# Kernel optimization log

Hardware: AMD Instinct MI355X
Metric: run time of the kernel (lower is better)

## Reference

```python
import math
import jax
import jax.numpy as jnp
from jax import lax
import numpy as np

D_MODEL = 2048
BATCH = 2
SEQ = 4096
DEPTH = 4

GRID_W = 64
CTX_LEN = 256
N_MIXERS = 3
EPS = 1e-6
ROPE_BASE = 10000.0
N_MOD = 6

DA_HEAD_DIM = 128
DA_HEADS = D_MODEL // (2 * DA_HEAD_DIM)
DA_WIDTH = 2 * DA_HEADS * DA_HEAD_DIM
DA_Q_BLOCK = 128

SG_CHUNK = 128
SG_GROUP_DIM = 128
SG_WIDTH = D_MODEL
SG_GROUPS = SG_WIDTH // SG_GROUP_DIM

RET_HEADS = D_MODEL // 256
RET_KEY_DIM = D_MODEL // RET_HEADS
RET_VAL_DIM = 2 * D_MODEL // RET_HEADS
RET_CHUNK = 128

FFN_HIDDEN = -((-8 * D_MODEL) // (3 * 256)) * 256


def rms_norm(x, gain=None):
    xf = x.astype(jnp.float32)
    y = (xf * lax.rsqrt(jnp.mean(xf * xf, axis=-1, keepdims=True) + EPS)).astype(x.dtype)
    return y if gain is None else y * gain


def modulate(h, shift, scale):
    return h * (1.0 + scale) + shift


def axial_rope_tables(n_tokens, head_dim, dtype):
    rows = n_tokens // GRID_W
    row = jnp.broadcast_to(jnp.arange(rows)[:, None], (rows, GRID_W)).reshape(-1).astype(jnp.float32)
    col = jnp.broadcast_to(jnp.arange(GRID_W)[None, :], (rows, GRID_W)).reshape(-1).astype(jnp.float32)
    n_freq = head_dim // 4
    inv_freq = ROPE_BASE ** (-jnp.arange(n_freq, dtype=jnp.float32) / n_freq)
    ang = jnp.concatenate([row[:, None] * inv_freq, col[:, None] * inv_freq], axis=-1)
    return jnp.cos(ang).astype(dtype), jnp.sin(ang).astype(dtype)


def apply_rope(x, cos, sin):
    shape = (x.shape[1],) + (1,) * (x.ndim - 3) + (cos.shape[-1],)
    cos = cos.reshape(shape)
    sin = sin.reshape(shape)
    x1, x2 = jnp.split(x, 2, axis=-1)
    return jnp.concatenate([x1 * cos - x2 * sin, x1 * sin + x2 * cos], axis=-1)


def swiglu(h, w_gate_up, w_down):
    a, g = jnp.split(h @ w_gate_up, 2, axis=-1)
    return (jax.nn.silu(a) * g) @ w_down


def diff_attn_core(q, k, v, lam, scale):
    s = jnp.einsum('bqhmd,bkhmd->bhmqk', q, k).astype(jnp.float32) * scale
    p = jax.nn.softmax(s, axis=-1)
    p_diff = p[:, :, 0] - lam * p[:, :, 1]
    return jnp.einsum('bhqk,bkhe->bqhe', p_diff.astype(v.dtype), v)


def diff_attention_mixer(hx, hc, w_qkv, w_o, lam_vecs, subln_g, lambda_init, cos, sin, need_ctx):
    def proj(h):
        b, n, _ = h.shape
        q, k, v = jnp.split(h @ w_qkv, 3, axis=-1)
        return (q.reshape(b, n, DA_HEADS, 2, DA_HEAD_DIM),
                k.reshape(b, n, DA_HEADS, 2, DA_HEAD_DIM),
                v.reshape(b, n, DA_HEADS, 2 * DA_HEAD_DIM))

    qx, kx, vx = proj(hx)
    qc, kc, vc = proj(hc)
    qx = apply_rope(qx, cos, sin)
    kx = apply_rope(kx, cos, sin)
    lv = lam_vecs.astype(jnp.float32)
    lam = jnp.exp(jnp.sum(lv[0] * lv[1])) - jnp.exp(jnp.sum(lv[2] * lv[3])) + lambda_init
    scale = DA_HEAD_DIM ** -0.5

    k_all = jnp.concatenate([kc, kx], axis=1)
    v_all = jnp.concatenate([vc, vx], axis=1)
    b, n = qx.shape[0], qx.shape[1]
    nb = n // DA_Q_BLOCK
    qb = qx.reshape(b, nb, DA_Q_BLOCK, DA_HEADS, 2, DA_HEAD_DIM).swapaxes(0, 1)
    ox = lax.map(lambda qq: diff_attn_core(qq, k_all, v_all, lam, scale), qb)
    ox = ox.swapaxes(0, 1).reshape(b, n, DA_HEADS, 2 * DA_HEAD_DIM)

    def finish(o):
        bb, nn = o.shape[0], o.shape[1]
        o = rms_norm(o, subln_g) * (1.0 - lambda_init)
        return o.reshape(bb, nn, DA_WIDTH) @ w_o

    yx = finish(ox)
    yc = finish(diff_attn_core(qc, kc, vc, lam, scale)) if need_ctx else None
    return yx, yc


def spatial_gating_mixer(h, w_in, v_gain, w_s, b_s, w_out):
    b, n, _ = h.shape
    z = jax.nn.gelu(h @ w_in, approximate=False)
    u, v = jnp.split(z, 2, axis=-1)
    v = rms_norm(v, v_gain)
    v = v.reshape(b, n // SG_CHUNK, SG_CHUNK, SG_GROUPS, SG_GROUP_DIM)
    v = jnp.einsum('gpq,bcqgd->bcpgd', w_s, v) + b_s.T[:, :, None]
    return (u * v.reshape(b, n, SG_WIDTH)) @ w_out


def retention_chunk_scan(q, k, v, log_gamma, state0):
    b, n, h, _ = q.shape
    dv = v.shape[-1]
    nc = n // RET_CHUNK

    def chunks(t):
        return t.reshape(b, nc, RET_CHUNK, h, t.shape[-1]).transpose(1, 0, 3, 2, 4)

    pos = jnp.arange(RET_CHUNK, dtype=jnp.float32)
    dist = pos[:, None] - pos[None, :]
    decay = jnp.where(dist >= 0, jnp.exp(log_gamma[:, None, None] * jnp.maximum(dist, 0.0)), 0.0)
    xi = jnp.exp(log_gamma[:, None] * (pos + 1.0))[..., None]
    zeta = jnp.exp(log_gamma[:, None] * (RET_CHUNK - 1.0 - pos))[..., None]
    g_chunk = jnp.exp(log_gamma * RET_CHUNK)[:, None, None]

    def step(s, qkv):
        qc, kc, vc = qkv
        scores = jnp.einsum('bhqd,bhkd->bhqk', qc, kc) * decay
        o = jnp.einsum('bhqk,bhke->bhqe', scores, vc) + jnp.einsum('bhqd,bhde->bhqe', qc, s) * xi
        s = g_chunk * s + jnp.einsum('bhkd,bhke->bhde', kc * zeta, vc)
        return s, o.astype(jnp.float32)

    s_final, o = lax.scan(step, state0, (chunks(q), chunks(k), chunks(v)))
    o = o.transpose(1, 0, 3, 2, 4).reshape(b, n, h, dv)
    return o, s_final


def retention_mixer(hx, hc, w_q, w_k, w_v, w_g, w_o, decay_param, cos, sin, need_ctx):
    log_gamma = -jnp.exp(decay_param.astype(jnp.float32))

    def proj(h):
        b, n, _ = h.shape
        q = (h @ w_q).reshape(b, n, RET_HEADS, RET_KEY_DIM)
        k = (h @ w_k).reshape(b, n, RET_HEADS, RET_KEY_DIM) * (RET_KEY_DIM ** -0.5)
        v = (h @ w_v).reshape(b, n, RET_HEADS, RET_VAL_DIM)
        return q, k, v

    qx, kx, vx = proj(hx)
    qx = apply_rope(qx, cos, sin)
    kx = apply_rope(kx, cos, sin)
    qc, kc, vc = proj(hc)
    s0 = jnp.zeros((hx.shape[0], RET_HEADS, RET_KEY_DIM, RET_VAL_DIM), jnp.float32)

    def flip(t):
        return jnp.flip(t, axis=1)

    oc_f, sc_f = retention_chunk_scan(qc, kc, vc, log_gamma[0], s0)
    oc_b, sc_b = retention_chunk_scan(flip(qc), flip(kc), flip(vc), log_gamma[1], s0)
    ox_f, _ = retention_chunk_scan(qx, kx, vx, log_gamma[0], sc_f)
    ox_b, _ = retention_chunk_scan(flip(qx), flip(kx), flip(vx), log_gamma[1], sc_b)

    def finish(o, h):
        b, n, _ = h.shape
        o = rms_norm(o).astype(h.dtype).reshape(b, n, RET_HEADS * RET_VAL_DIM)
        return (jax.nn.silu(h @ w_g) * o) @ w_o

    yx = finish(ox_f + flip(ox_b), hx)
    yc = finish(oc_f + flip(oc_b), hc) if need_ctx else None
    return yx, yc


def setup_inputs(seed: int = 0) -> dict:
    key = jax.random.key(seed)
    keys = iter(jax.random.split(key, 40))

    def nrm(shape, std=1.0):
        return jax.random.normal(next(keys), shape, jnp.float32) * std

    d = D_MODEL
    n_a, n_b, n_c = [len(range(kind, DEPTH, N_MIXERS)) for kind in range(N_MIXERS)]
    gamma = 1.0 - 2.0 ** (-5.0 - np.arange(RET_HEADS))
    decay0 = jnp.asarray(np.log(-np.log(gamma)), jnp.float32)
    ret_qk = RET_HEADS * RET_KEY_DIM
    ret_v = RET_HEADS * RET_VAL_DIM
    return {
        'x': nrm((BATCH, SEQ, d)),
        'c': nrm((BATCH, d)),
        'ctx': nrm((BATCH, CTX_LEN, d)),
        'c_ctx': nrm((d,)),
        'ada_w': nrm((DEPTH, d, N_MOD * d), 0.5 * d ** -0.5),
        'ada_b': nrm((DEPTH, N_MOD * d), 0.01),
        'norm_mix_g': 1.0 + nrm((DEPTH, d), 0.02),
        'norm_ffn_g': 1.0 + nrm((DEPTH, d), 0.02),
        'ffn_w_gate_up': nrm((DEPTH, d, 2 * FFN_HIDDEN), d ** -0.5),
        'ffn_w_down': nrm((DEPTH, FFN_HIDDEN, d), FFN_HIDDEN ** -0.5),
        'da_w_qkv': nrm((n_a, d, 3 * DA_WIDTH), d ** -0.5),
        'da_w_o': nrm((n_a, DA_WIDTH, d), DA_WIDTH ** -0.5),
        'da_lambda': nrm((n_a, 4, DA_HEAD_DIM), 0.1),
        'da_subln_g': 1.0 + nrm((n_a, 2 * DA_HEAD_DIM), 0.02),
        'sg_w_in': nrm((n_b, d, 2 * SG_WIDTH), d ** -0.5),
        'sg_v_g': 1.0 + nrm((n_b, SG_WIDTH), 0.02),
        'sg_w_s': nrm((n_b, SG_GROUPS, SG_CHUNK, SG_CHUNK), SG_CHUNK ** -0.5),
        'sg_b_s': 1.0 + nrm((n_b, SG_GROUPS, SG_CHUNK), 0.02),
        'sg_w_out': nrm((n_b, SG_WIDTH, d), SG_WIDTH ** -0.5),
        'ret_w_q': nrm((n_c, d, ret_qk), d ** -0.5),
        'ret_w_k': nrm((n_c, d, ret_qk), d ** -0.5),
        'ret_w_v': nrm((n_c, d, ret_v), d ** -0.5),
        'ret_w_g': nrm((n_c, d, ret_v), d ** -0.5),
        'ret_w_o': nrm((n_c, ret_v, d), ret_v ** -0.5),
        'ret_decay': decay0 + nrm((n_c, 2, RET_HEADS), 0.05),
        'final_norm_g': 1.0 + nrm((d,), 0.02),
    }


def reference(x, c, ctx, c_ctx, ada_w, ada_b, norm_mix_g, norm_ffn_g, ffn_w_gate_up, ffn_w_down,
              da_w_qkv, da_w_o, da_lambda, da_subln_g,
              sg_w_in, sg_v_g, sg_w_s, sg_b_s, sg_w_out,
              ret_w_q, ret_w_k, ret_w_v, ret_w_g, ret_w_o, ret_decay, final_norm_g):
    n_lat = x.shape[1]
    da_cos, da_sin = axial_rope_tables(n_lat, DA_HEAD_DIM, x.dtype)
    ret_cos, ret_sin = axial_rope_tables(n_lat, RET_KEY_DIM, x.dtype)
    silu_c = jax.nn.silu(c)
    silu_cc = jax.nn.silu(c_ctx)

    for i in range(DEPTH):
        last = i == DEPTH - 1
        kind = i % N_MIXERS
        j = i // N_MIXERS
        mod_x = (silu_c @ ada_w[i] + ada_b[i])[:, None, :]
        mod_c = silu_cc @ ada_w[i] + ada_b[i]
        sx1, cx1, gx1, sx2, cx2, gx2 = jnp.split(mod_x, N_MOD, axis=-1)
        sc1, cc1, gc1, sc2, cc2, gc2 = jnp.split(mod_c, N_MOD, axis=-1)

        hx = modulate(rms_norm(x, norm_mix_g[i]), sx1, cx1)
        hc = modulate(rms_norm(ctx, norm_mix_g[i]), sc1, cc1)
        if kind == 0:
            lambda_init = 0.8 - 0.6 * math.exp(-0.3 * i)
            yx, yc = diff_attention_mixer(hx, hc, da_w_qkv[j], da_w_o[j], da_lambda[j], da_subln_g[j],
                                          lambda_init, da_cos, da_sin, not last)
        elif kind == 1:
            yx = spatial_gating_mixer(hx, sg_w_in[j], sg_v_g[j], sg_w_s[j], sg_b_s[j], sg_w_out[j])
            yc = None if last else spatial_gating_mixer(hc, sg_w_in[j], sg_v_g[j], sg_w_s[j], sg_b_s[j], sg_w_out[j])
        else:
            yx, yc = retention_mixer(hx, hc, ret_w_q[j], ret_w_k[j], ret_w_v[j], ret_w_g[j], ret_w_o[j],
                                     ret_decay[j], ret_cos, ret_sin, not last)

        x = x + gx1 * yx
        x = x + gx2 * swiglu(modulate(rms_norm(x, norm_ffn_g[i]), sx2, cx2), ffn_w_gate_up[i], ffn_w_down[i])
        if not last:
            ctx = ctx + gc1 * yc
            ctx = ctx + gc2 * swiglu(modulate(rms_norm(ctx, norm_ffn_g[i]), sc2, cc2),
                                     ffn_w_gate_up[i], ffn_w_down[i])

    return rms_norm(x, final_norm_g)
```

## Files before the change

kernel.hip:

```cpp
#include <hip/hip_runtime.h>
#include <cstdio>
#include <cstdint>

constexpr int DM = 2048, NB = 2, SEQ = 4096, CTXL = 256, TB = SEQ + CTXL  , MALL = NB * TB  ;
constexpr int FFH = 5632, DEPTH = 4;
constexpr float EPSN = 1e-6f;

namespace pg8 {
#define PG8_LAS __attribute__((address_space(3)))
typedef unsigned short bf16_t;
typedef short bf16x8 __attribute__((ext_vector_type(8)));
typedef float f32x4 __attribute__((ext_vector_type(4)));
typedef unsigned u32x4 __attribute__((ext_vector_type(4)));
constexpr int BM = 256, BK = 64, HALF = 128, HTB = HALF * BK * 2  , STAGE_BYTES = 8 * HTB, NXCD = 8, WGM = 8;

__host__ __device__ __forceinline__ int lds_byte(int r, int c) { const int st = (r >> 4) * 2 + (c >> 5), rr = r & 15, cc = c & 31, ob = rr * 64 + cc * 2; return st * 1024 + (ob ^ (((ob >> 9) & 1) << 5)); }
__host__ __device__ __forceinline__ void stage_rc(int b, int& R, int& C) { const int st = b / 1024, sb = b % 1024, swz = sb ^ (((sb >> 9) & 1) << 5); R = (st >> 1) * 16 + swz / 64; C = (st & 1) * 32 + (swz % 64) / 2; }
__host__ __device__ __forceinline__ int perm32(int rho) { const int n = rho >> 4, i = rho & 15; return 8 * (i >> 2) + 4 * n + (i & 3); }

struct Unit { int pm, pn; };
struct Gemm { const bf16_t* A; const bf16_t* Bt; int M, N, K; };


struct Order {
    int nM, nN, nwg, G, c, skip;
    __device__ __forceinline__ void init(int nM_, int nN_, int G_, int c_, int skip_) { nM = nM_; nN = nN_; nwg = nM * nN; G = G_; c = c_; skip = skip_; }
    __device__ __forceinline__ bool next(int i, Unit& u) const {
        const long L = (long)i * G + c; if (L >= nwg) return false;
        int wgid = (int)L; { const int q = nwg / NXCD, r = nwg % NXCD, xcd = wgid % NXCD, off = wgid / NXCD; wgid = (xcd < r ? xcd * (q + 1) : r * (q + 1) + (xcd - r) * q) + off; }
        const int nig = WGM * nN, gid = wgid / nig, fm = gid * WGM, gsz = (nM - fm) < WGM ? (nM - fm) : WGM;
        int pm = fm + ((wgid % nig) % gsz); u.pn = (wgid % nig) / gsz;
        if (skip) pm = pm + 1 + (pm >= 16 ? 1 : 0);
        u.pm = pm; return true;
    }
    __device__ __forceinline__ void a_ready(const Unit&) const {}
    __device__ __forceinline__ void done(const Unit&) const {}
};

__device__ __forceinline__ unsigned cvt_pk_bf16(float lo, float hi) { unsigned r; asm volatile("v_cvt_pk_bf16_f32 %0, %1, %2" : "=v"(r) : "v"(lo), "v"(hi)); return r; }
typedef float f32x2 __attribute__((ext_vector_type(2)));
__device__ __forceinline__ f32x2 gelu_pk(f32x2 v) {
    const f32x2 av = __builtin_elementwise_abs(v), d = av * 0.2316418882f + 1.0f;
    f32x2 t; t.x = __builtin_amdgcn_rcpf(d.x); t.y = __builtin_amdgcn_rcpf(d.y);
    f32x2 q = t * 0.5307027145f + (-0.7265760135f); q = q * t + 0.7107068705f; q = q * t + (-0.142248368f); q = q * t + 0.127414796f; q = q * t;
    const f32x2 s = (v * v) * (-0.72134752044f);
    f32x2 e; e.x = __builtin_amdgcn_exp2f(s.x); e.y = __builtin_amdgcn_exp2f(s.y);
    const f32x2 m = v * (q * e), r = v - m;
    f32x2 o; o.x = v.x < 0.f ? m.x : r.x; o.y = v.y < 0.f ? m.y : r.y; return o;
}
__device__ __forceinline__ f32x4 gelu4(f32x4 v) { const f32x2 a = gelu_pk((f32x2){v[0], v[1]}), b = gelu_pk((f32x2){v[2], v[3]}); return (f32x4){a.x, a.y, b.x, b.y}; }
__device__ __forceinline__ float silu1(float x) { return x * __builtin_amdgcn_rcpf(1.0f + __builtin_amdgcn_exp2f(-1.4426950408889634f * x)); }
__device__ __forceinline__ f32x4 silu4(f32x4 v) { return (f32x4){silu1(v[0]), silu1(v[1]), silu1(v[2]), silu1(v[3])}; }
__device__ __forceinline__ u32x4 pack8(f32x4 a, f32x4 b) { u32x4 w; w.x = cvt_pk_bf16(a[0], a[1]); w.y = cvt_pk_bf16(a[2], a[3]); w.z = cvt_pk_bf16(b[0], b[1]); w.w = cvt_pk_bf16(b[2], b[3]); return w; }
__device__ __forceinline__ int cvec_of_panel(int pm) { return (pm % 17 == 0) ? 2 : pm / 17; }

struct EpiRes {
    static constexpr bool PERM = false, AFTER_DRAIN = false;
    float* X; const float* modl; int gofs;
    __device__ __forceinline__ void operator()(const f32x4 (&acc)[2][2][4][2], const Unit& u, int wr, int wc, int fr, int fq) const {
        const float* gate = modl + cvec_of_panel(u.pm) * 12288 + gofs;
        const int row0 = u.pm * BM + wr * 64 + fr, col0 = u.pn * BM + wc * 32 + 4 * fq;
        f32x4 gv[2][2];
#pragma unroll
        for (int bj = 0; bj < 2; ++bj)
#pragma unroll
            for (int n = 0; n < 2; ++n) gv[bj][n] = *(const f32x4*)(gate + col0 + bj * HALF + n * 16);
#pragma unroll
        for (int ai = 0; ai < 2; ++ai)
#pragma unroll
            for (int m = 0; m < 4; ++m) { float* rowp = X + (size_t)(row0 + ai * HALF + m * 16) * DM + col0;
#pragma unroll
                for (int bj = 0; bj < 2; ++bj)
#pragma unroll
                    for (int n = 0; n < 2; ++n) { f32x4* p = (f32x4*)(rowp + bj * HALF + n * 16); *p = *p + gv[bj][n] * acc[ai][bj][m][n]; } }
    }
};
struct EpiSwiglu {
    static constexpr bool PERM = true, AFTER_DRAIN = false;
    bf16_t* H;
    __device__ __forceinline__ void operator()(const f32x4 (&acc)[2][2][4][2], const Unit& u, int wr, int wc, int fr, int fq) const {
        const int row0 = u.pm * BM + wr * 64 + fr, col0 = u.pn * HALF + wc * 32 + 8 * fq;
#pragma unroll
        for (int ai = 0; ai < 2; ++ai)
#pragma unroll
            for (int m = 0; m < 4; ++m) { bf16_t* rowp = H + (size_t)(row0 + ai * HALF + m * 16) * FFH + col0;
                const f32x4 o0 = silu4(acc[ai][0][m][0]) * acc[ai][1][m][0], o1 = silu4(acc[ai][0][m][1]) * acc[ai][1][m][1];
                *(u32x4*)rowp = pack8(o0, o1); }
    }
};
struct EpiQkvDa {
    static constexpr bool PERM = true, AFTER_DRAIN = false;
    bf16_t *Q, *K, *V; const float *rc, *rs;
    __device__ __forceinline__ void operator()(const f32x4 (&acc)[2][2][4][2], const Unit& u, int wr, int wc, int fr, int fq) const {
        const int row0 = u.pm * BM + wr * 64 + fr;
        if (u.pn >= 16) {
            const int col0 = (u.pn - 16) * BM + wc * 32 + 8 * fq;
#pragma unroll
            for (int ai = 0; ai < 2; ++ai)
#pragma unroll
                for (int m = 0; m < 4; ++m) { bf16_t* rowp = V + (size_t)(row0 + ai * HALF + m * 16) * DM + col0;
#pragma unroll
                    for (int bj = 0; bj < 2; ++bj) *(u32x4*)(rowp + bj * HALF) = pack8(acc[ai][bj][m][0], acc[ai][bj][m][1]); }
        } else {
            bf16_t* dst = (u.pn < 8) ? Q : K; const int h = u.pn & 7;
            const bool lat = (u.pm % 17) != 0; const int tb = (u.pm / 17) * TB + CTXL;
            const int mp = wc >> 1, dd0 = (wc & 1) * 32 + 8 * fq, colb = h * 256 + mp * 128 + dd0;
#pragma unroll
            for (int ai = 0; ai < 2; ++ai)
#pragma unroll
                for (int m = 0; m < 4; ++m) { const int row = row0 + ai * HALF + m * 16;
                    f32x4 o1a = acc[ai][0][m][0], o1b = acc[ai][0][m][1], o2a = acc[ai][1][m][0], o2b = acc[ai][1][m][1];
                    if (lat) { const size_t to = (size_t)(row - tb) * 64 + dd0;
                        const f32x4 ca = *(const f32x4*)(rc + to), cb = *(const f32x4*)(rc + to + 4), sa = *(const f32x4*)(rs + to), sb = *(const f32x4*)(rs + to + 4);
                        const f32x4 x1a = o1a, x1b = o1b, x2a = o2a, x2b = o2b;
                        o1a = x1a * ca - x2a * sa; o2a = x1a * sa + x2a * ca; o1b = x1b * cb - x2b * sb; o2b = x1b * sb + x2b * cb; }
                    bf16_t* rowp = dst + (size_t)row * DM + colb;
                    *(u32x4*)rowp = pack8(o1a, o1b); *(u32x4*)(rowp + 64) = pack8(o2a, o2b); }
        }
    }
};
struct EpiSgIn {
    static constexpr bool PERM = true, AFTER_DRAIN = false;
    bf16_t *U, *V; float* VSS;
    __device__ __forceinline__ void operator()(const f32x4 (&acc)[2][2][4][2], const Unit& u, int wr, int wc, int fr, int fq) const {
        const int row0 = u.pm * BM + wr * 64 + fr; const bool isv = u.pn >= 8;
        bf16_t* dst = isv ? V : U; const int col0 = (u.pn & 7) * BM + wc * 32 + 8 * fq;
#pragma unroll
        for (int ai = 0; ai < 2; ++ai)
#pragma unroll
            for (int m = 0; m < 4; ++m) { const int row = row0 + ai * HALF + m * 16; bf16_t* rowp = dst + (size_t)row * DM + col0; float ss = 0.f;
#pragma unroll
                for (int bj = 0; bj < 2; ++bj) { const f32x4 v0 = gelu4(acc[ai][bj][m][0]), v1 = gelu4(acc[ai][bj][m][1]);
                    ss += (v0[0] * v0[0] + v0[1] * v0[1]) + (v0[2] * v0[2] + v0[3] * v0[3]) + (v1[0] * v1[0] + v1[1] * v1[1]) + (v1[2] * v1[2] + v1[3] * v1[3]);
                    *(u32x4*)(rowp + bj * HALF) = pack8(v0, v1); }
                if (isv) { ss += __shfl_xor(ss, 16); ss += __shfl_xor(ss, 32); if (fq == 0) VSS[(size_t)row * 32 + (u.pn - 8) * 4 + wc] = ss; } }
    }
};
struct EpiRet {
    static constexpr bool PERM = true, AFTER_DRAIN = false;
    bf16_t *Q, *K, *V, *Gt; const float *rc, *rs;
    __device__ __forceinline__ void operator()(const f32x4 (&acc)[2][2][4][2], const Unit& u, int wr, int wc, int fr, int fq) const {
        const int row0 = u.pm * BM + wr * 64 + fr;
        if (u.pn >= 16) {
            const bool isg = u.pn >= 32; bf16_t* dst = isg ? Gt : V; const int col0 = ((u.pn - 16) & 15) * BM + wc * 32 + 8 * fq;
#pragma unroll
            for (int ai = 0; ai < 2; ++ai)
#pragma unroll
                for (int m = 0; m < 4; ++m) { bf16_t* rowp = dst + (size_t)(row0 + ai * HALF + m * 16) * 4096 + col0;
#pragma unroll
                    for (int bj = 0; bj < 2; ++bj) { f32x4 v0 = acc[ai][bj][m][0], v1 = acc[ai][bj][m][1]; if (isg) { v0 = silu4(v0); v1 = silu4(v1); }
                        *(u32x4*)(rowp + bj * HALF) = pack8(v0, v1); } }
        } else {
            const bool isk = u.pn >= 8; bf16_t* dst = isk ? K : Q; const int h = u.pn & 7; const float sc = isk ? 0.0625f : 1.0f;
            const bool lat = (u.pm % 17) != 0; const int tb = (u.pm / 17) * TB + CTXL;
            const int p0 = wc * 32 + 8 * fq, colb = h * 256 + p0;
#pragma unroll
            for (int ai = 0; ai < 2; ++ai)
#pragma unroll
                for (int m = 0; m < 4; ++m) { const int row = row0 + ai * HALF + m * 16;
                    f32x4 o1a = acc[ai][0][m][0], o1b = acc[ai][0][m][1], o2a = acc[ai][1][m][0], o2b = acc[ai][1][m][1];
                    if (lat) { const size_t to = (size_t)(row - tb) * 128 + p0;
                        const f32x4 ca = *(const f32x4*)(rc + to), cb = *(const f32x4*)(rc + to + 4), sa = *(const f32x4*)(rs + to), sb = *(const f32x4*)(rs + to + 4);
                        const f32x4 x1a = o1a, x1b = o1b, x2a = o2a, x2b = o2b;
                        o1a = x1a * ca - x2a * sa; o2a = x1a * sa + x2a * ca; o1b = x1b * cb - x2b * sb; o2b = x1b * sb + x2b * cb; }
                    bf16_t* rowp = dst + (size_t)row * DM + colb;
                    *(u32x4*)rowp = pack8(o1a * sc, o1b * sc); *(u32x4*)(rowp + 128) = pack8(o2a * sc, o2b * sc); }
        }
    }
};

template <class Epi, class Sched, bool ALIGN_EPI = false, bool SP2 = false>
__device__ __forceinline__ void gemm_phase(const int tid, PG8_LAS unsigned char* lds, const Gemm g, const Sched& S, const Epi& E) {
    const int wid = __builtin_amdgcn_readfirstlane(tid >> 6), lane = tid & 63, wr = wid >> 2, wc = wid & 3, fr = lane & 15, fq = lane >> 4;
    const int K = g.K, nt = K / BK;
    unsigned voffA[2], voffB[2];
#pragma unroll
    for (int i = 0; i < 2; ++i) { int R, C; stage_rc(tid * 16 + i * 8192, R, C); const int Rb = Epi::PERM ? ((R & ~31) + perm32(R & 31)) : R;
        voffA[i] = (unsigned)(R * K + C) * 2u; voffB[i] = (unsigned)(Rb * K + C) * 2u; }
    const size_t kstep = (size_t)(BK * 2);
    const size_t hstep = (size_t)HALF * K * 2;
    const size_t tstep = 2 * hstep;
    const unsigned ldsw = (unsigned)wid * 1024u;
    const int aoff = lds_byte(wr * 64 + fr, fq * 8), boff = lds_byte(wc * 32 + fr, fq * 8);
#define PG8_SA(b, h) (((b) * 2 + (h)) * HTB)
#define PG8_SB(b, h) ((4 + (b) * 2 + (h)) * HTB)
#define PG8_STAGE(bufoff, gbase, voff) do { _Pragma("unroll") for (int _i = 0; _i < 2; ++_i) \
        __builtin_amdgcn_global_load_lds((const unsigned*)((const char*)(gbase) + (voff)[_i]), (PG8_LAS unsigned*)(lds + (bufoff) + ldsw + _i * 8192), 16, 0, 0); } while (0)
#define PG8_LDA(dst, b, h) do { _Pragma("unroll") for (int m = 0; m < 4; ++m) _Pragma("unroll") for (int k = 0; k < 2; ++k) dst[m][k] = *(const PG8_LAS bf16x8*)(lds + PG8_SA(b, h) + aoff + m * 2048 + k * 1024); } while (0)
#define PG8_LDB(dst, b, h) do { _Pragma("unroll") for (int n = 0; n < 2; ++n) _Pragma("unroll") for (int k = 0; k < 2; ++k) dst[n][k] = *(const PG8_LAS bf16x8*)(lds + PG8_SB(b, h) + boff + n * 2048 + k * 1024); } while (0)
#define PG8_MMA(ai, bj, At, Bt) do { __builtin_amdgcn_s_setprio(1); _Pragma("unroll") for (int m = 0; m < 4; ++m) _Pragma("unroll") for (int n = 0; n < 2; ++n) _Pragma("unroll") for (int k = 0; k < 2; ++k) \
        acc[ai][bj][m][n] = __builtin_amdgcn_mfma_f32_16x16x32_bf16(Bt[n][k], At[m][k], acc[ai][bj][m][n], 0, 0, 0); __builtin_amdgcn_s_setprio(0); } while (0)
#define PG8_WAIT_V(n) asm volatile("s_waitcnt vmcnt(" #n ")" ::: "memory")
#define PG8_WAIT_L(n) asm volatile("s_waitcnt lgkmcnt(" #n ")" ::: "memory")
#define PG8_BAR __builtin_amdgcn_s_barrier()
#define PG8_SCHED __builtin_amdgcn_sched_barrier(0)
    Unit cur, nxt; int ui = 0;
    if (!S.next(0, cur)) return;
    f32x4 acc[2][2][4][2];
#pragma unroll
    for (int a = 0; a < 2; ++a)
#pragma unroll
        for (int b = 0; b < 2; ++b)
#pragma unroll
            for (int m = 0; m < 4; ++m)
#pragma unroll
                for (int n = 0; n < 2; ++n) acc[a][b][m][n] = (f32x4){0.f, 0.f, 0.f, 0.f};
    bf16x8 At[4][2], B0[2][2], B1[2][2];
    const char* cA = (const char*)g.A + (size_t)cur.pm * tstep; const char* cB = (const char*)g.Bt + (size_t)cur.pn * tstep;
    S.a_ready(cur);
    if constexpr (SP2) {
        PG8_STAGE(PG8_SB(0, 0), cB, voffB); PG8_STAGE(PG8_SB(0, 1), cB + hstep, voffB); PG8_STAGE(PG8_SA(0, 0), cA, voffA); PG8_STAGE(PG8_SA(0, 1), cA + hstep, voffA);
        if (wr == 1) PG8_BAR;
        PG8_WAIT_V(2); PG8_BAR;
        PG8_STAGE(PG8_SB(1, 0), cB + kstep, voffB); PG8_STAGE(PG8_SA(1, 0), cA + kstep, voffA); PG8_STAGE(PG8_SB(1, 1), cB + hstep + kstep, voffB);
        PG8_WAIT_V(6); PG8_BAR;
    } else {
        PG8_STAGE(PG8_SB(0, 0), cB, voffB); PG8_STAGE(PG8_SA(0, 0), cA, voffA); PG8_STAGE(PG8_SB(0, 1), cB + hstep, voffB); PG8_STAGE(PG8_SA(0, 1), cA + hstep, voffA);
        if (wr == 1) PG8_BAR;
        PG8_WAIT_V(4); PG8_BAR;
        PG8_STAGE(PG8_SB(1, 0), cB + kstep, voffB); PG8_STAGE(PG8_SA(1, 0), cA + kstep, voffA); PG8_STAGE(PG8_SB(1, 1), cB + hstep + kstep, voffB);
        PG8_WAIT_V(6); PG8_BAR;
    }
    for (;;) {
        const bool has_next = S.next(ui + 1, nxt);
        const char* nA = has_next ? (const char*)g.A + (size_t)nxt.pm * tstep : cA; const char* nB = has_next ? (const char*)g.Bt + (size_t)nxt.pn * tstep : cB;
        for (int t = 0; t < nt; t += 2) {
            const bool last = (t == nt - 2);
            const char* a1 = cA + (size_t)(t + 1) * kstep;
            const char* a2 = last ? nA : cA + (size_t)(t + 2) * kstep; const char* b2 = last ? nB : cB + (size_t)(t + 2) * kstep;
            const char* a3 = a2 + kstep; const char* b3 = b2 + kstep;
            if (last && has_next) S.a_ready(nxt);
            if constexpr (SP2) {
            PG8_LDB(B0, 0, 0); PG8_LDB(B1, 0, 1); PG8_SCHED; PG8_LDA(At, 0, 0); PG8_STAGE(PG8_SA(1, 1), a1 + hstep, voffA);
            PG8_WAIT_V(8); PG8_WAIT_L(0); PG8_BAR; PG8_MMA(0, 0, At, B0); PG8_MMA(0, 1, At, B1); PG8_BAR; PG8_SCHED;
            PG8_LDA(At, 0, 1); PG8_STAGE(PG8_SB(0, 0), b2, voffB); PG8_STAGE(PG8_SB(0, 1), b2 + hstep, voffB); PG8_STAGE(PG8_SA(0, 0), a2, voffA);
            PG8_WAIT_V(8); PG8_WAIT_L(0); PG8_BAR; PG8_MMA(1, 0, At, B0); PG8_MMA(1, 1, At, B1); PG8_BAR; PG8_SCHED;
            PG8_LDB(B0, 1, 0); PG8_LDB(B1, 1, 1); PG8_SCHED; PG8_LDA(At, 1, 0); PG8_STAGE(PG8_SA(0, 1), a2 + hstep, voffA);
            PG8_WAIT_V(8); PG8_WAIT_L(0); PG8_BAR; PG8_MMA(0, 0, At, B0); PG8_MMA(0, 1, At, B1); PG8_BAR; PG8_SCHED;
            PG8_LDA(At, 1, 1); PG8_STAGE(PG8_SB(1, 0), b3, voffB); PG8_STAGE(PG8_SB(1, 1), b3 + hstep, voffB); PG8_STAGE(PG8_SA(1, 0), a3, voffA);
            PG8_WAIT_V(8); PG8_WAIT_L(0); PG8_BAR; PG8_MMA(1, 0, At, B0); PG8_MMA(1, 1, At, B1); PG8_BAR; PG8_SCHED;
            } else {
            PG8_LDB(B0, 0, 0); PG8_SCHED; PG8_LDA(At, 0, 0); PG8_STAGE(PG8_SA(1, 1), a1 + hstep, voffA);
            PG8_WAIT_L(8); PG8_BAR; PG8_WAIT_L(0); PG8_MMA(0, 0, At, B0); PG8_BAR; PG8_SCHED;
            PG8_LDB(B1, 0, 1); PG8_STAGE(PG8_SB(0, 0), b2, voffB);
            PG8_BAR; PG8_WAIT_L(0); PG8_MMA(0, 1, At, B1); PG8_BAR;
            PG8_LDA(At, 0, 1); PG8_STAGE(PG8_SA(0, 0), a2, voffA);
            PG8_BAR; PG8_WAIT_L(0); PG8_MMA(1, 0, At, B0); PG8_BAR; PG8_SCHED;
            PG8_STAGE(PG8_SB(0, 1), b2 + hstep, voffB);
            PG8_WAIT_V(6); PG8_BAR; PG8_MMA(1, 1, At, B1); PG8_BAR;
            PG8_LDB(B0, 1, 0); PG8_SCHED; PG8_LDA(At, 1, 0); PG8_STAGE(PG8_SA(0, 1), a2 + hstep, voffA);
            PG8_WAIT_L(8); PG8_BAR; PG8_WAIT_L(0); PG8_MMA(0, 0, At, B0); PG8_BAR; PG8_SCHED;
            PG8_LDB(B1, 1, 1); PG8_STAGE(PG8_SB(1, 0), b3, voffB);
            PG8_BAR; PG8_WAIT_L(0); PG8_MMA(0, 1, At, B1); PG8_BAR;
            PG8_LDA(At, 1, 1); PG8_STAGE(PG8_SA(1, 0), a3, voffA);
            PG8_BAR; PG8_WAIT_L(0); PG8_MMA(1, 0, At, B0); PG8_BAR; PG8_SCHED;
            PG8_STAGE(PG8_SB(1, 1), b3 + hstep, voffB);
            PG8_WAIT_V(6); PG8_BAR; PG8_MMA(1, 1, At, B1); PG8_BAR;
            }
        }
        if constexpr (ALIGN_EPI) { if (wr == 0) PG8_BAR; }
        if constexpr (!Epi::AFTER_DRAIN) { E(acc, cur, wr, wc, fr, fq); S.done(cur); }
        if (!has_next) break;
#pragma unroll
        for (int a = 0; a < 2; ++a)
#pragma unroll
            for (int b = 0; b < 2; ++b)
#pragma unroll
                for (int m = 0; m < 4; ++m)
#pragma unroll
                    for (int n = 0; n < 2; ++n) acc[a][b][m][n] = (f32x4){0.f, 0.f, 0.f, 0.f};
        cur = nxt; cA = nA; cB = nB; ++ui;
        if constexpr (ALIGN_EPI) { if (wr == 1) PG8_BAR; }
    }
    PG8_WAIT_V(0);
    if constexpr (!ALIGN_EPI) { if (wr == 0) PG8_BAR; }
    PG8_BAR;
    if constexpr (Epi::AFTER_DRAIN) { E.fused(acc, cur, wr, wc, fr, fq, lds, wid, lane); S.done(cur); }
#undef PG8_SA
#undef PG8_SB
#undef PG8_STAGE
#undef PG8_LDA
#undef PG8_LDB
#undef PG8_MMA
#undef PG8_WAIT_V
#undef PG8_WAIT_L
#undef PG8_BAR
#undef PG8_SCHED
}
}
namespace att {
typedef unsigned short bf16;
constexpr int   D = 128, NW = 8, QBLK = 32, KVBLK = 64;
constexpr float SCALE = 0.088388347648318440f;
constexpr float THR = 8.f;
#ifndef ATT_SDEPTH
#define ATT_SDEPTH 1
#endif
constexpr int SDEPTH = ATT_SDEPTH;
constexpr size_t SHM_V = KVBLK * D * 2, SHM_K = KVBLK * D * 2, SHM_ATTN = 2 * SHM_V + 2 * SHM_K + NW * 64 * 4;
using bf16x8 = __attribute__((ext_vector_type(8))) short;
using s16x4  = __attribute__((ext_vector_type(4))) short;
using f32x16 = __attribute__((ext_vector_type(16))) float;
using f32x8  = __attribute__((ext_vector_type(8))) float;
using u32x4  = __attribute__((ext_vector_type(4))) unsigned;
#define KSWZ(row, colB) ((row) * 256 + ((colB) ^ (((row) & 7) << 4)))
#define SBAR() __builtin_amdgcn_sched_barrier(0)
__device__ __forceinline__ int crow(int r, int hi) { return (r & 3) + 8 * (r >> 2) + 4 * hi; }
__device__ __forceinline__ unsigned cvtpk(float lo, float hi) {
  unsigned r; asm volatile("v_cvt_pk_bf16_f32 %0, %1, %2" : "=v"(r) : "v"(lo), "v"(hi)); return r;
}
__device__ __forceinline__ void partialSM(f32x16& p0, f32x16& p1, float& m_reg, float& mn, float& alpha) {
  constexpr float C = SCALE * 1.4426950408889634f;
  float pmax = p0[0]; for (int r = 1; r < 16; ++r) pmax = fmaxf(pmax, p0[r]); for (int r = 0; r < 16; ++r) pmax = fmaxf(pmax, p1[r]);
  { auto rr = __builtin_amdgcn_permlane32_swap(__float_as_uint(pmax), __float_as_uint(pmax), false, false);
    pmax = fmaxf(__uint_as_float(rr[0]), __uint_as_float(rr[1])); }
  if (__builtin_expect(__all(pmax - m_reg <= THR / SCALE), 1)) { mn = m_reg; alpha = 1.f; }
  else { mn = fmaxf(m_reg, pmax); alpha = __builtin_amdgcn_exp2f((m_reg - mn) * C); m_reg = mn; }
  float mnC = -mn * C;
  for (int r = 0; r < 16; ++r) p0[r] = fmaf(p0[r], C, mnC); for (int r = 0; r < 16; ++r) p1[r] = fmaf(p1[r], C, mnC);
  for (int r = 0; r < 16; ++r) p0[r] = __builtin_amdgcn_exp2f(p0[r]);
}
__device__ __forceinline__ void finishSM(f32x16& p0, f32x16& p1, float alpha, float& l_reg, bf16x8& pa0, bf16x8& pa1, bf16x8& pa2, bf16x8& pa3) {
  for (int r = 0; r < 16; ++r) p1[r] = __builtin_amdgcn_exp2f(p1[r]);
  float ps = 0; for (int r = 0; r < 16; ++r) ps += p0[r]; for (int r = 0; r < 16; ++r) ps += p1[r];
  { auto rr = __builtin_amdgcn_permlane32_swap(__float_as_uint(ps), __float_as_uint(ps), false, false);
    ps = __uint_as_float(rr[0]) + __uint_as_float(rr[1]); }
  l_reg = l_reg * alpha + ps;
#define PK4(P, BASE, OUT) do { unsigned a0 = cvtpk(P[BASE + 0], P[BASE + 1]), a1 = cvtpk(P[BASE + 2], P[BASE + 3]);   \
    unsigned b0 = cvtpk(P[BASE + 4], P[BASE + 5]), b1 = cvtpk(P[BASE + 6], P[BASE + 7]);                              \
    auto r0 = __builtin_amdgcn_permlane32_swap(a0, b0, false, false); auto r1 = __builtin_amdgcn_permlane32_swap(a1, b1, false, false); \
    u32x4 w = {r0[0], r1[0], r0[1], r1[1]}; OUT = *reinterpret_cast<bf16x8*>(&w); } while (0)
  PK4(p0, 0, pa0); PK4(p0, 8, pa1); PK4(p1, 0, pa2); PK4(p1, 8, pa3);
#undef PK4
}
__device__ __forceinline__ void qkt(f32x16& p0, f32x16& p1, const bf16* Ks, const bf16x8* qr, int r32, int hi) {
  p0 = f32x16{}; p1 = f32x16{};
  for (int d0 = 0; d0 < 8; ++d0) { int cb = (d0 * 16 + hi * 8) * 2;
    bf16x8 b0 = *reinterpret_cast<const bf16x8*>((const char*)Ks + KSWZ(r32, cb));
    bf16x8 b1 = *reinterpret_cast<const bf16x8*>((const char*)Ks + KSWZ(32 + r32, cb));
    p0 = __builtin_amdgcn_mfma_f32_32x32x16_bf16(b0, qr[d0], p0, 0, 0, 0);
    p1 = __builtin_amdgcn_mfma_f32_32x32x16_bf16(b1, qr[d0], p1, 0, 0, 0); }
}
__device__ __forceinline__ int v_st(int k, int c) { const int kk = (k & ~0xC) | ((k & 4) << 1) | ((k & 8) >> 1); return ((kk >> 3) * 4 + (c >> 5)) * 512 + ((kk & 7) * 32 + (c & 31)) * 2; }
__device__ __forceinline__ int v_rd_base(int lane) { return ((lane & 3) << 3) | (((lane >> 2) & 3) << 6) | (((lane >> 4) & 1) << 5) | (((lane >> 5) & 1) << 8); }
constexpr int v_rd_off(int d0, int ks, int half) { return d0 * 512 + ks * 4096 + half * 2048; }
template <int OFF> __device__ __forceinline__ s16x4 tr_read(int vb) {
  s16x4 r; asm volatile("ds_read_b64_tr_b16 %0, %1 offset:%2" : "=&v"(r) : "v"(vb), "i"(OFF) : "memory"); return r;
}
template <int D0> __device__ __forceinline__ void pv_one(f32x16& od, int vb, bf16x8 pa0, bf16x8 pa1, bf16x8 pa2, bf16x8 pa3) {
  const s16x4 l0 = tr_read<v_rd_off(D0, 0, 0)>(vb), h0 = tr_read<v_rd_off(D0, 0, 1)>(vb), l1 = tr_read<v_rd_off(D0, 1, 0)>(vb), h1 = tr_read<v_rd_off(D0, 1, 1)>(vb);
  const s16x4 l2 = tr_read<v_rd_off(D0, 2, 0)>(vb), h2 = tr_read<v_rd_off(D0, 2, 1)>(vb), l3 = tr_read<v_rd_off(D0, 3, 0)>(vb), h3 = tr_read<v_rd_off(D0, 3, 1)>(vb);
  asm volatile("s_waitcnt lgkmcnt(0)" ::: "memory"); SBAR();
#define PK(L, H) (bf16x8){L[0], L[1], L[2], L[3], H[0], H[1], H[2], H[3]}
  od = __builtin_amdgcn_mfma_f32_32x32x16_bf16(pa0, PK(l0, h0), od, 0, 0, 0);
  od = __builtin_amdgcn_mfma_f32_32x32x16_bf16(pa1, PK(l1, h1), od, 0, 0, 0);
  od = __builtin_amdgcn_mfma_f32_32x32x16_bf16(pa2, PK(l2, h2), od, 0, 0, 0);
  od = __builtin_amdgcn_mfma_f32_32x32x16_bf16(pa3, PK(l3, h3), od, 0, 0, 0);
#undef PK
}
__device__ __forceinline__ void pv_d0(f32x16* o, int vb, bf16x8 pa0, bf16x8 pa1, bf16x8 pa2, bf16x8 pa3) {
  pv_one<0>(o[0], vb, pa0, pa1, pa2, pa3); pv_one<1>(o[1], vb, pa0, pa1, pa2, pa3); pv_one<2>(o[2], vb, pa0, pa1, pa2, pa3); pv_one<3>(o[3], vb, pa0, pa1, pa2, pa3);
}

template <int LDQ, int LDK, int LDO>
__device__ __forceinline__ void attn_dense_body(const int tid, const bf16* __restrict__ Qb, const bf16* __restrict__ Kh, const bf16* __restrict__ Vh,
                                                float* __restrict__ Ob, int seq, char* lds) {

  const int wid = tid >> 6, lane = tid & 63, r32 = lane & 31, hi = lane >> 5;
  bf16* V_lds = (bf16*)lds; bf16* K_lds = (bf16*)(lds + 2 * SHM_V);
  float* ws = (float*)(lds + 2 * SHM_V + 2 * SHM_K) + wid * 64; float* li_l = ws; float* al_l = ws + 32;
  float m_reg = -1e30f, l_reg = 0; f32x16 o[4] = {}; bf16x8 qr[8];
  const bf16* Qw = Qb + (long)(wid * QBLK + r32) * LDQ + hi * 8;
#pragma unroll
  for (int d0 = 0; d0 < 8; ++d0) qr[d0] = *reinterpret_cast<const bf16x8*>(Qw + d0 * 16);
  const int sr = tid >> 4, sc = (tid & 15) * 8, vst0 = v_st(sr, sc), vst1 = v_st(32 + sr, sc);
  const int vb0 = (int)(uintptr_t)V_lds + v_rd_base(lane);
  struct { bf16x8 vs0, vs1, ks0, ks1; } sr_[SDEPTH];
#define SLOAD(i, k0) do { sr_[i].vs0 = (*reinterpret_cast<const bf16x8*>(&Vh[(long)((k0) + sr) * LDK + sc])); sr_[i].vs1 = (*reinterpret_cast<const bf16x8*>(&Vh[(long)((k0) + 32 + sr) * LDK + sc])); \
    sr_[i].ks0 = (*reinterpret_cast<const bf16x8*>(&Kh[(long)((k0) + sr) * LDK + sc])); sr_[i].ks1 = (*reinterpret_cast<const bf16x8*>(&Kh[(long)((k0) + 32 + sr) * LDK + sc])); } while (0)
#define SWRITE(b, i) do { *(bf16x8*)((char*)V_lds + (b) * SHM_V + vst0) = sr_[i].vs0;          \
    *(bf16x8*)((char*)V_lds + (b) * SHM_V + vst1) = sr_[i].vs1; int kc = sc * 2;               \
    *(bf16x8*)((char*)K_lds + (b) * SHM_K + KSWZ(sr, kc)) = sr_[i].ks0;                       \
    *(bf16x8*)((char*)K_lds + (b) * SHM_K + KSWZ(32 + sr, kc)) = sr_[i].ks1; } while (0)
#define SWAIT() do { if constexpr (SDEPTH == 2) asm volatile("s_waitcnt vmcnt(4)" ::: "memory"); else asm volatile("s_waitcnt vmcnt(0)" ::: "memory"); } while (0)
#define RESC(a) do { if (__any((a) < 1.f)) { if (hi == 0) al_l[r32] = (a); asm volatile("s_waitcnt lgkmcnt(0)" ::: "memory"); \
    for (int d = 0; d < 4; ++d) for (int r = 0; r < 16; ++r) o[d][r] *= al_l[crow(r, hi)]; } } while (0)
  f32x16 pA0, pA1, pB0, pB1; float mnA, mnB, alA, alB; bf16x8 pa0, pa1, pa2, pa3; const int NT = seq / KVBLK;
  constexpr int SE = 0, SO = SDEPTH - 1;
  SLOAD(SE, 0); asm volatile("s_waitcnt vmcnt(0)" ::: "memory"); SWRITE(0, SE); __syncthreads();
  qkt(pA0, pA1, K_lds, qr, r32, hi); partialSM(pA0, pA1, m_reg, mnA, alA);
  SLOAD(SO, KVBLK); if constexpr (SDEPTH == 2) { if (2 < NT) SLOAD(SE, 2 * KVBLK); }
  SWAIT(); SWRITE(1, SO); __syncthreads();
  for (int j = 1; j + 1 < NT; j += 2) {
    SBAR(); qkt(pB0, pB1, (bf16*)((char*)K_lds + SHM_K), qr, r32, hi);
    finishSM(pA0, pA1, alA, l_reg, pa0, pa1, pa2, pa3); SBAR();
    SLOAD(SO, (j + SDEPTH) * KVBLK); SBAR();
    pv_d0(o, vb0, pa0, pa1, pa2, pa3); partialSM(pB0, pB1, m_reg, mnB, alB);
    __syncthreads(); SWAIT(); SWRITE(0, SE);
    RESC(alB); __syncthreads();
    SBAR(); qkt(pA0, pA1, K_lds, qr, r32, hi);
    finishSM(pB0, pB1, alB, l_reg, pa0, pa1, pa2, pa3); SBAR();
    if (SDEPTH == 1 || j + 3 < NT) SLOAD(SE, (j + 1 + SDEPTH) * KVBLK); SBAR();
    pv_d0(o, vb0 + (int)SHM_V, pa0, pa1, pa2, pa3); partialSM(pA0, pA1, m_reg, mnA, alA);
    __syncthreads(); SWAIT(); SWRITE(1, SO);
    RESC(alA); __syncthreads();
  }
  SBAR(); qkt(pB0, pB1, (bf16*)((char*)K_lds + SHM_K), qr, r32, hi);
  finishSM(pA0, pA1, alA, l_reg, pa0, pa1, pa2, pa3); SBAR();
  pv_d0(o, vb0, pa0, pa1, pa2, pa3); partialSM(pB0, pB1, m_reg, mnB, alB);
  __syncthreads(); RESC(alB);
  finishSM(pB0, pB1, alB, l_reg, pa0, pa1, pa2, pa3); SBAR();
  pv_d0(o, vb0 + (int)SHM_V, pa0, pa1, pa2, pa3);
  if (hi == 0) li_l[r32] = l_reg; asm volatile("s_waitcnt lgkmcnt(0)" ::: "memory");
  float rli[16];
#pragma unroll
  for (int r = 0; r < 16; ++r) rli[r] = __builtin_amdgcn_rcpf(li_l[crow(r, hi)]);
  float* Ow = Ob + (long)(wid * QBLK) * LDO;
#pragma unroll
  for (int r = 0; r < 16; ++r) { int orow = crow(r, hi);
    for (int d0 = 0; d0 < 4; ++d0) Ow[(long)orow * LDO + d0 * 32 + r32] = o[d0][r] * rli[r]; }
#undef SLOAD
#undef SWRITE
#undef SWAIT
#undef RESC
}
}
#define GAS __attribute__((address_space(1)))
#define LAS __attribute__((address_space(3)))
typedef unsigned short bf16;
typedef unsigned v4u __attribute__((ext_vector_type(4)));
typedef unsigned v2u __attribute__((ext_vector_type(2)));
typedef float f32x4 __attribute__((ext_vector_type(4)));
typedef short bf16x8 __attribute__((ext_vector_type(8)));
typedef GAS unsigned gu32;
#define RLX_AGENT __ATOMIC_RELAXED, __HIP_MEMORY_SCOPE_AGENT
#define LDS_WAIT() asm volatile("s_waitcnt lgkmcnt(0)" ::: "memory")
#define VM_WAIT() asm volatile("s_waitcnt vmcnt(0)" ::: "memory")
__device__ __forceinline__ unsigned f2bf(float f) { unsigned u = __builtin_bit_cast(unsigned, f); return (u + 0x7fffu + ((u >> 16) & 1u)) >> 16; }
__device__ __forceinline__ unsigned pk2(float lo, float hi) { return f2bf(lo) | (f2bf(hi) << 16); }
__device__ __forceinline__ float bf_lo(unsigned w) { return __builtin_bit_cast(float, w << 16); }
__device__ __forceinline__ float bf_hi(unsigned w) { return __builtin_bit_cast(float, w & 0xffff0000u); }
__device__ __forceinline__ float wave_sum(float v) {
#pragma unroll
    for (int o = 1; o < 64; o <<= 1) v += __shfl_xor(v, o);
    return v;
}
__device__ __forceinline__ f32x4 mfma16(bf16x8 a, bf16x8 b, f32x4 c) { return __builtin_amdgcn_mfma_f32_16x16x32_bf16(a, b, c, 0, 0, 0); }

__device__ __forceinline__ const float* in_ptr(const LAS unsigned long long* TBL, int i) {
    const unsigned long long v = TBL[i]; const unsigned lo = __builtin_amdgcn_readfirstlane((unsigned)v), hi = __builtin_amdgcn_readfirstlane((unsigned)(v >> 32));
    return (const float*)(const GAS float*)(uintptr_t)(((unsigned long long)hi << 32) | lo);
}
#define INP(i) in_ptr(TBL, i)

#define XB_TMO      128
#define XB_XCNT(j)  (256  + 64 * (j))
#define XB_XSUB(j)  (1280 + 64 * (j))
#define XB_XGEN(j)  (2304 + 64 * (j))
#define XB_TOP      3328
#define XB_TOPGEN   3392
#define XCD_BAR_WORDS 3456
#define XB_SPIN_CAP (1u << 18)

__device__ __forceinline__ unsigned xb_ld(unsigned* p)              { return __hip_atomic_load(p, __ATOMIC_RELAXED, __HIP_MEMORY_SCOPE_AGENT); }
__device__ __forceinline__ unsigned xb_add(unsigned* p, unsigned v) { return __hip_atomic_fetch_add(p, v, __ATOMIC_RELAXED, __HIP_MEMORY_SCOPE_AGENT); }
__device__ __forceinline__ unsigned xb_xcc_id() { return (unsigned)__builtin_amdgcn_s_getreg((3 << 11) | 20) & 0xFu; }
#define XB_SPIN(cond, bar) do { unsigned _sp = 0; while (cond) { __builtin_amdgcn_s_sleep(1); \
    if ((++_sp & 255u) == 0u) { if (xb_ld(&(bar)[XB_TMO])) break; if (_sp > XB_SPIN_CAP) { atomicAdd(&(bar)[XB_TMO], 1u); break; } } } } while (0)

struct XcdBarrier {
    unsigned* bar; unsigned x;
    volatile LAS unsigned* st;
};

__device__ __forceinline__ XcdBarrier xcd_barrier_post(unsigned* bar, volatile LAS unsigned* st) {
    XcdBarrier b; b.bar = bar; b.x = xb_xcc_id(); b.st = st;
    if (threadIdx.x == 0) (void)xb_add(&bar[XB_XCNT(b.x)], 1u);
    return b;
}
__device__ __forceinline__ void xcd_barrier_complete(unsigned* bar, unsigned x, unsigned& nloc, unsigned& nx) {
    const unsigned G = gridDim.x * gridDim.y * gridDim.z;
    unsigned sum, cnt, mine, sp = 0u;
    for (;;) {
        sum = 0u; cnt = 0u; mine = 0u;
#pragma unroll
        for (unsigned j = 0; j < 16; ++j) { const unsigned c = xb_ld(&bar[XB_XCNT(j)]); sum += c; cnt += (c > 0u) ? 1u : 0u; mine = (j == x) ? c : mine; }
        if (sum == G) break;
        __builtin_amdgcn_s_sleep(1);
        if ((++sp & 255u) == 0u) { if (xb_ld(&bar[XB_TMO])) break; if (sp > XB_SPIN_CAP) { atomicAdd(&bar[XB_TMO], 1u); break; } }
    }
    nloc = mine > 0u ? mine : 1u; nx = cnt > 0u ? cnt : 1u;
}

__device__ __forceinline__ void xcd_barrier(const XcdBarrier& b) {
    asm volatile("s_waitcnt vmcnt(0)" ::: "memory");
    __syncthreads();
    if (threadIdx.x == 0) {
        unsigned* bar = b.bar;
        __builtin_amdgcn_s_waitcnt(0);
        unsigned nloc = b.st[0], nx = b.st[1];
        if (nloc == 0u) { xcd_barrier_complete(bar, b.x, nloc, nx); b.st[0] = nloc; b.st[1] = nx; }
        const unsigned old = xb_add(&bar[XB_XSUB(b.x)], 1u);
        const unsigned gen = old / nloc;
        if (old + 1u == (gen + 1u) * nloc) {
            __builtin_amdgcn_fence(__ATOMIC_RELEASE, "agent");
            asm volatile("s_waitcnt vmcnt(0)" ::: "memory");
            const unsigned og = xb_add(&bar[XB_TOP], 1u);
            const unsigned tg = og / nx;
            if (og + 1u == (tg + 1u) * nx) xb_add(&bar[XB_TOPGEN], 1u);
            else XB_SPIN(xb_ld(&bar[XB_TOPGEN]) == tg, bar);
            __builtin_amdgcn_fence(__ATOMIC_ACQUIRE, "agent");
            xb_add(&bar[XB_XGEN(b.x)], 1u);
            asm volatile("s_waitcnt vmcnt(0)" ::: "memory");
        } else {
            XB_SPIN(xb_ld(&bar[XB_XGEN(b.x)]) == gen, bar);
            __builtin_amdgcn_fence(__ATOMIC_ACQUIRE, "agent");
            asm volatile("s_waitcnt vmcnt(0)" ::: "memory");
        }
    }
    __syncthreads();
}
constexpr size_t MiB = 1u << 20;
constexpr size_t WS_CTL = 0, CTL_ZERO_BYTES = 1 * MiB;
constexpr size_t WS_MODP = 1 * MiB;
constexpr size_t WS_MOD = 6 * MiB;
constexpr size_t WS_RCDA = 7 * MiB, WS_RSDA = 8 * MiB;
constexpr size_t WS_RCRT = 9 * MiB, WS_RSRT = 11 * MiB;
constexpr size_t WS_VSS = 13 * MiB;
constexpr size_t WS_WQKV = 16 * MiB;
constexpr size_t WS_WODA = 64 * MiB;
constexpr size_t WS_WSGI = 80 * MiB, WS_WSGO = 96 * MiB;
constexpr size_t WS_WRET = 104 * MiB, WS_WRETO = 152 * MiB;
constexpr size_t WS_WGU = 168 * MiB;
constexpr size_t WS_WD = 344 * MiB;
constexpr size_t WS_X = 432 * MiB;
constexpr size_t WS_HN = 500 * MiB;
constexpr size_t WS_HID = 534 * MiB;
constexpr size_t WS_ACT = 628 * MiB;
constexpr size_t WS_END = 1172 * MiB;
constexpr size_t A34 = 34 * MiB;
constexpr int CW_BAR = 4096;

constexpr int LDS_BYTES = 147456, MISC_OFF = 139264;

struct Args { const float* in[26]; float* out; unsigned char* ws; int ph_lo, ph_hi; };
enum { I_X = 0, I_C, I_CTX, I_CCTX, I_ADAW, I_ADAB, I_NMG, I_NFG, I_WGU, I_WD, I_DAQKV, I_DAO, I_DALAM, I_DASUB, I_SGIN, I_SGVG, I_SGWS, I_SGBS, I_SGOUT,
       I_RQ, I_RK, I_RV, I_RG, I_RO, I_RDEC, I_FNG };

struct TJob { const float* W; bf16* WT; int K, N, kind, row_off; };
__device__ __forceinline__ int dest_row(int kind, int n0) {
    if (kind == 1) {
        if (n0 >= 4096) return n0;
        const int sec = n0 >> 11, r = n0 & 2047, h = r >> 8, m = (r >> 7) & 1, hf = (r >> 6) & 1;
        return sec * 2048 + h * 256 + hf * 128 + m * 64;
    }
    if (kind == 2) {
        if (n0 < FFH) return (n0 >> 7) * 256 + (n0 & 127);
        const int n1 = n0 - FFH; return (n1 >> 7) * 256 + 128 + (n1 & 127);
    }
    return n0;
}
__device__ __forceinline__ void transpose_item(const TJob& J, int item, LAS bf16* scr, int lane) {
    const int nblk = J.N >> 6, kb = item / nblk, nb = item - kb * nblk, k0 = kb << 6, n0 = nb << 6;
    const int drow = J.row_off + dest_row(J.kind, n0);
    const float* src = J.W + (size_t)(k0 + (lane >> 4)) * J.N + n0 + 4 * (lane & 15);
    f32x4 v[16];
#pragma unroll
    for (int i = 0; i < 16; ++i) v[i] = *(const f32x4*)(src + (size_t)(4 * i) * J.N);
#pragma unroll
    for (int i = 0; i < 16; ++i) { const int kk = (lane >> 4) + 4 * i; LAS unsigned* d = (LAS unsigned*)(scr + kk * 66 + 4 * (lane & 15));
        d[0] = pg8::cvt_pk_bf16(v[i].x, v[i].y); d[1] = pg8::cvt_pk_bf16(v[i].z, v[i].w); }
    LDS_WAIT();
    const int c = lane & 7;
#pragma unroll
    for (int j = 0; j < 8; ++j) { const int n = (lane >> 3) + 8 * j; const LAS bf16* s = scr + (8 * c) * 66 + n;
        v4u o; o.x = (unsigned)s[0] | ((unsigned)s[66] << 16); o.y = (unsigned)s[132] | ((unsigned)s[198] << 16);
        o.z = (unsigned)s[264] | ((unsigned)s[330] << 16); o.w = (unsigned)s[396] | ((unsigned)s[462] << 16);
        *(v4u*)(J.WT + (size_t)(drow + n) * J.K + k0 + 8 * c) = o; }
    LDS_WAIT();
}
__device__ __forceinline__ void gemv_item(const float* ada_w, float* MODP, const LAS float* SC, int it, int lane) {
    const int l = it / 384, rem = it - l * 384, ks = rem / 48, nc = rem - ks * 48;
    const float* Wp = ada_w + ((size_t)l * 2048 + ks * 256) * 12288 + nc * 256 + 4 * lane;
    f32x4 a0 = {0.f, 0.f, 0.f, 0.f}, a1 = a0, a2 = a0;
    for (int k = 0; k < 256; k += 16) {
        f32x4 w[16];
#pragma unroll
        for (int i = 0; i < 16; ++i) w[i] = *(const f32x4*)(Wp + (size_t)(k + i) * 12288);
#pragma unroll
        for (int i = 0; i < 16; ++i) { const int kk = ks * 256 + k + i; const float s0 = SC[kk], s1 = SC[2048 + kk], s2 = SC[4096 + kk];
            a0 += w[i] * s0; a1 += w[i] * s1; a2 += w[i] * s2; }
    }
    float* o = MODP + ((size_t)(ks * 4 + l) * 3) * 12288 + nc * 256 + 4 * lane;
    *(f32x4*)o = a0; *(f32x4*)(o + 12288) = a1; *(f32x4*)(o + 24576) = a2;
}

__device__ __forceinline__ void prologue_phase(const LAS unsigned long long* TBL, unsigned char* ws, LAS unsigned char* lds, int tid, int lane, int wave, int gw, int NGW) {
    LAS float* SC = (LAS float*)(lds + 69632);
    for (int idx = tid; idx < 3 * 2048; idx += 512) { const float cv = (idx < 4096) ? INP(I_C)[idx] : INP(I_CCTX)[idx - 4096]; SC[idx] = cv / (1.0f + __expf(-cv)); }
    __syncthreads();
    LAS bf16* scr = (LAS bf16*)(lds + wave * 8448);
    constexpr int N_GEMV = 4 * 8 * 48, N_T = 53248, N_XC = MALL, N_ROPE = SEQ, N_ALL = N_GEMV + N_T + N_XC + N_ROPE;
    for (int it = gw; it < N_ALL; it += NGW) {
        if (it < N_GEMV) { gemv_item(INP(I_ADAW), (float*)(ws + WS_MODP), SC, it, lane); continue; }
        int r = it - N_GEMV;
        if (r < N_T) {
            TJob J; bool found = false;
#define TJ(src_, dst_, K_, N_, kind_, ro_) { const int n_ = ((K_) >> 6) * ((N_) >> 6); if (!found) { if (r < n_) { J.W = (src_); J.WT = (bf16*)(dst_); J.K = (K_); J.N = (N_); J.kind = (kind_); J.row_off = (ro_); found = true; } else r -= n_; } }
            TJ(INP(I_WGU), ws + WS_WGU, 2048, 11264, 2, 0)
            TJ(INP(I_WGU) + (size_t)1 * 2048 * 11264, ws + WS_WGU + 44 * MiB, 2048, 11264, 2, 0)
            TJ(INP(I_WGU) + (size_t)2 * 2048 * 11264, ws + WS_WGU + 88 * MiB, 2048, 11264, 2, 0)
            TJ(INP(I_WGU) + (size_t)3 * 2048 * 11264, ws + WS_WGU + 132 * MiB, 2048, 11264, 2, 0)
            TJ(INP(I_WD), ws + WS_WD, 5632, 2048, 0, 0)
            TJ(INP(I_WD) + (size_t)1 * 5632 * 2048, ws + WS_WD + 22 * MiB, 5632, 2048, 0, 0)
            TJ(INP(I_WD) + (size_t)2 * 5632 * 2048, ws + WS_WD + 44 * MiB, 5632, 2048, 0, 0)
            TJ(INP(I_WD) + (size_t)3 * 5632 * 2048, ws + WS_WD + 66 * MiB, 5632, 2048, 0, 0)
            TJ(INP(I_DAQKV), ws + WS_WQKV, 2048, 6144, 1, 0)
            TJ(INP(I_DAQKV) + (size_t)2048 * 6144, ws + WS_WQKV + 24 * MiB, 2048, 6144, 1, 0)
            TJ(INP(I_DAO), ws + WS_WODA, 2048, 2048, 0, 0)
            TJ(INP(I_DAO) + (size_t)2048 * 2048, ws + WS_WODA + 8 * MiB, 2048, 2048, 0, 0)
            TJ(INP(I_SGIN), ws + WS_WSGI, 2048, 4096, 0, 0)
            TJ(INP(I_SGOUT), ws + WS_WSGO, 2048, 2048, 0, 0)
            TJ(INP(I_RQ), ws + WS_WRET, 2048, 2048, 0, 0)
            TJ(INP(I_RK), ws + WS_WRET, 2048, 2048, 0, 2048)
            TJ(INP(I_RV), ws + WS_WRET, 2048, 4096, 0, 4096)
            TJ(INP(I_RG), ws + WS_WRET, 2048, 4096, 0, 8192)
            TJ(INP(I_RO), ws + WS_WRETO, 4096, 2048, 0, 0)
#undef TJ
            if (found) transpose_item(J, r, scr, lane);
            continue;
        }
        r -= N_T;
        if (r < N_XC) {
            const int b = r / TB, i = r - b * TB;
            const float* src = (i < CTXL) ? INP(I_CTX) + (size_t)(b * CTXL + i) * DM : INP(I_X) + (size_t)(b * SEQ + i - CTXL) * DM;
            float* dst = (float*)(ws + WS_X) + (size_t)r * DM;
#pragma unroll
            for (int j = 0; j < 8; ++j) *(f32x4*)(dst + 256 * j + 4 * lane) = *(const f32x4*)(src + 256 * j + 4 * lane);
            continue;
        }
        r -= N_XC;
        {
            const float rowp = (float)(r >> 6), colp = (float)(r & 63);
            { const int f = lane & 31; const float inv = __builtin_amdgcn_exp2f(-(float)f * (13.287712379549449f / 32.0f)); const float ang = ((lane < 32) ? rowp : colp) * inv;
              const float rev = ang * 0.15915494309189535f, fr = rev - floorf(rev);
              ((float*)(ws + WS_RCDA))[(size_t)r * 64 + lane] = __builtin_amdgcn_cosf(fr); ((float*)(ws + WS_RSDA))[(size_t)r * 64 + lane] = __builtin_amdgcn_sinf(fr); }
#pragma unroll
            for (int q = 0; q < 2; ++q) { const int j = lane + 64 * q, f = j & 63; const float inv = __builtin_amdgcn_exp2f(-(float)f * (13.287712379549449f / 64.0f)); const float ang = ((j < 64) ? rowp : colp) * inv;
              const float rev = ang * 0.15915494309189535f, fr = rev - floorf(rev);
              ((float*)(ws + WS_RCRT))[(size_t)r * 128 + j] = __builtin_amdgcn_cosf(fr); ((float*)(ws + WS_RSRT))[(size_t)r * 128 + j] = __builtin_amdgcn_sinf(fr); }
        }
    }
    __syncthreads();
}
__device__ __forceinline__ void modreduce_phase(const LAS unsigned long long* TBL, unsigned char* ws, int gtid, int gthreads) {
    const float* MODP = (const float*)(ws + WS_MODP); float* MOD = (float*)(ws + WS_MOD);
    for (int idx = gtid; idx < 36864; idx += gthreads) {
        const int e = idx * 4, l = e / 36864, rem = e - l * 36864, j = rem / 12288, n = rem - j * 12288;
        f32x4 s = *(const f32x4*)(INP(I_ADAB) + l * 12288 + n);
#pragma unroll
        for (int ks = 0; ks < 8; ++ks) s += *(const f32x4*)(MODP + ((size_t)(ks * 4 + l) * 3 + j) * 12288 + n);
        *(f32x4*)(MOD + e) = s;
    }
}
__device__ __forceinline__ void norm_phase(LAS unsigned char* lds, int tid, int lane, int gw, int NGW, const float* X, bf16* HN, const float* gain, const float* modl, int sofs, int cofs, bool skipctx) {
    LAS float* A = (LAS float*)lds; LAS float* Bv = A + 3 * 2048;
    for (int idx = tid; idx < 3 * 2048; idx += 512) { const int j = idx >> 11, c = idx & 2047; A[idx] = gain[c] * (1.0f + modl[j * 12288 + cofs + c]); Bv[idx] = modl[j * 12288 + sofs + c]; }
    __syncthreads();
    for (int r = gw; r < MALL; r += NGW) {
        const int b = r / TB, i = r - b * TB, jv = (i < CTXL) ? 2 : b;
        if (skipctx && jv == 2) continue;
        const float* xr = X + (size_t)r * DM + 4 * lane;
        f32x4 v[8]; float ss = 0.f;
#pragma unroll
        for (int j = 0; j < 8; ++j) { v[j] = *(const f32x4*)(xr + 256 * j); ss += (v[j].x * v[j].x + v[j].y * v[j].y) + (v[j].z * v[j].z + v[j].w * v[j].w); }
        ss = wave_sum(ss); const float rstd = 1.0f / sqrtf(ss * (1.0f / 2048.0f) + EPSN);
        const LAS float* Aj = A + jv * 2048 + 4 * lane; const LAS float* Bj = Bv + jv * 2048 + 4 * lane;
        bf16* hr = HN + (size_t)r * DM + 4 * lane;
#pragma unroll
        for (int j = 0; j < 8; ++j) { const f32x4 aa = *(const LAS f32x4*)(Aj + 256 * j), bb = *(const LAS f32x4*)(Bj + 256 * j); const f32x4 h = v[j] * rstd * aa + bb;
            v2u o; o.x = pg8::cvt_pk_bf16(h.x, h.y); o.y = pg8::cvt_pk_bf16(h.z, h.w); *(v2u*)(hr + 256 * j) = o; }
    }
    __syncthreads();
}
__device__ __forceinline__ void final_norm_phase(int lane, int gw, int NGW, const float* X, float* out, const float* gain) {
    for (int r = gw; r < NB * SEQ; r += NGW) {
        const int b = r / SEQ, t = r - b * SEQ; const float* xr = X + (size_t)(b * TB + CTXL + t) * DM + 4 * lane;
        f32x4 v[8]; float ss = 0.f;
#pragma unroll
        for (int j = 0; j < 8; ++j) { v[j] = *(const f32x4*)(xr + 256 * j); ss += (v[j].x * v[j].x + v[j].y * v[j].y) + (v[j].z * v[j].z + v[j].w * v[j].w); }
        ss = wave_sum(ss); const float rstd = 1.0f / sqrtf(ss * (1.0f / 2048.0f) + EPSN);
        float* orow = out + (size_t)r * DM + 4 * lane;
#pragma unroll
        for (int j = 0; j < 8; ++j) *(f32x4*)(orow + 256 * j) = v[j] * rstd * *(const f32x4*)(gain + 256 * j + 4 * lane);
    }
}
__device__ __forceinline__ void da_attn_phase(char* ldsg, int tid, int vcu, int G, const bf16* Q, const bf16* K, const bf16* V, float* OF, bool need_ctx) {
    const int nlat = 1024, total = nlat + (need_ctx ? 64 : 0);
#pragma unroll 1
    for (int u = vcu; u < total; u += G) {
        int head, qb; if (u < nlat) { head = u >> 4; qb = 1 + (u & 15); } else { head = u - nlat; qb = 0; }
        const int b = head >> 5, h = (head >> 2) & 7, m = (head >> 1) & 1, vh = head & 1;
        const size_t rb = (size_t)b * TB;
        const bf16* Qb = Q + (rb + (size_t)qb * 256) * DM + h * 256 + m * 128;
        const bf16* Kh = K + rb * DM + h * 256 + m * 128;
        const bf16* Vh = V + rb * DM + h * 256 + vh * 128;
        float* Ob = OF + (rb + (size_t)qb * 256) * 4096 + (h * 2 + m) * 256 + vh * 128;
        att::attn_dense_body<DM, DM, 4096>(tid, Qb, Kh, Vh, Ob, qb == 0 ? CTXL : TB, ldsg);
        __syncthreads();
    }
}
__device__ __forceinline__ void da_combine_phase(int lane, int gw, int NGW, const float* OF, bf16* DAO, const float* lamv, const float* subg, float lambda_init, bool need_ctx) {
    float sa = lamv[lane] * lamv[128 + lane] + lamv[64 + lane] * lamv[192 + lane], sb = lamv[256 + lane] * lamv[384 + lane] + lamv[320 + lane] * lamv[448 + lane];
    sa = wave_sum(sa); sb = wave_sum(sb);
    const float lam = expf(sa) - expf(sb) + lambda_init, post = 1.0f - lambda_init;
    const f32x4 g4 = *(const f32x4*)(subg + 4 * lane) * post;
    for (int r = gw; r < MALL; r += NGW) {
        const int i = r % TB; if (!need_ctx && i < CTXL) continue;
        const float* orow = OF + (size_t)r * 4096 + 4 * lane; bf16* drow = DAO + (size_t)r * DM + 4 * lane;
#pragma unroll
        for (int h = 0; h < 8; ++h) {
            const f32x4 o1 = *(const f32x4*)(orow + h * 512), o2 = *(const f32x4*)(orow + h * 512 + 256); const f32x4 o = o1 - o2 * lam;
            float ss = (o.x * o.x + o.y * o.y) + (o.z * o.z + o.w * o.w); ss = wave_sum(ss);
            const float rstd = 1.0f / sqrtf(ss * (1.0f / 256.0f) + EPSN); const f32x4 y = o * rstd * g4;
            v2u w; w.x = pg8::cvt_pk_bf16(y.x, y.y); w.y = pg8::cvt_pk_bf16(y.z, y.w); *(v2u*)(drow + h * 256) = w;
        }
    }
}
__device__ __forceinline__ void sg_phase(LAS unsigned char* lds, int tid, int lane, int wave, int vcu, int G, const bf16* U, const bf16* V, const float* VSS,
                                         const float* w_s, const float* b_s, const float* v_gain, bf16* Gout) {
    LAS bf16* vL = (LAS bf16*)lds;
    LAS bf16* wL = (LAS bf16*)(lds + 33280);
    LAS float* rs = (LAS float*)(lds + 68096);
    const int l15 = lane & 15, l4 = lane >> 4;
    for (int unit = vcu; unit < 68 * 16; unit += G) {
        const int ci = unit >> 4, g = unit & 15, row0 = ci * 128;
        __syncthreads();
        if (tid < 128) { const float* p = VSS + (size_t)(row0 + tid) * 32; float s = 0.f;
#pragma unroll
            for (int k = 0; k < 32; ++k) s += p[k];
            rs[tid] = 1.0f / sqrtf(s * (1.0f / 2048.0f) + EPSN); }
        { const int q = tid >> 2, c0 = (tid & 3) * 32; const v4u* src = (const v4u*)(V + (size_t)(row0 + q) * DM + g * 128 + c0); LAS unsigned* d = (LAS unsigned*)(vL + q * 130 + c0);
#pragma unroll
          for (int k = 0; k < 4; ++k) { const v4u x = src[k]; d[4 * k] = x.x; d[4 * k + 1] = x.y; d[4 * k + 2] = x.z; d[4 * k + 3] = x.w; } }
        __syncthreads();
        { const int p = tid >> 2, q0 = (tid & 3) * 32; const float* src = w_s + ((size_t)g * 128 + p) * 128 + q0;
#pragma unroll
          for (int k = 0; k < 4; ++k) { const f32x4 a = *(const f32x4*)(src + 8 * k), b = *(const f32x4*)(src + 8 * k + 4); const LAS float* r8 = rs + q0 + 8 * k;
              const f32x4 ra = *(const LAS f32x4*)r8, rb = *(const LAS f32x4*)(r8 + 4);
              *(LAS v4u*)(wL + p * 136 + q0 + 8 * k) = pg8::pack8(a * ra, b * rb); } }
        __syncthreads();
        bf16x8 aF[4];
#pragma unroll
        for (int kk = 0; kk < 4; ++kk) { const LAS bf16* s = vL + (32 * kk + 8 * l4) * 130 + 16 * wave + l15;
#pragma unroll
            for (int jj = 0; jj < 8; ++jj) aF[kk][jj] = (short)s[jj * 130]; }
        f32x4 acc[8];
#pragma unroll
        for (int pt = 0; pt < 8; ++pt) { acc[pt] = (f32x4){0.f, 0.f, 0.f, 0.f};
#pragma unroll
            for (int kk = 0; kk < 4; ++kk) { const bf16x8 bF = *(const LAS bf16x8*)(wL + (16 * pt + l15) * 136 + 32 * kk + 8 * l4); acc[pt] = mfma16(aF[kk], bF, acc[pt]); } }
        const int col = g * 128 + 16 * wave + 4 * l4; const f32x4 gn = *(const f32x4*)(v_gain + col);
#pragma unroll
        for (int pt = 0; pt < 8; ++pt) { const int p = 16 * pt + l15; const float bs = b_s[g * 128 + p]; const size_t off = (size_t)(row0 + p) * DM + col;
            const v2u uu = *(const v2u*)(U + off); const f32x4 sv = gn * acc[pt] + bs;
            v2u o; o.x = pg8::cvt_pk_bf16(bf_lo(uu.x) * sv.x, bf_hi(uu.x) * sv.y); o.y = pg8::cvt_pk_bf16(bf_lo(uu.y) * sv.z, bf_hi(uu.y) * sv.w); *(v2u*)(Gout + off) = o; }
    }
    __syncthreads();
}
__device__ __forceinline__ void ret_intra_phase(LAS unsigned char* lds, int tid, int lane, int wave, int vcu, int G, const bf16* Q, const bf16* K, const bf16* V, float* OI, const float* decay) {
    LAS bf16* PL = (LAS bf16*)lds;
    LAS bf16* vL = (LAS bf16*)(lds + 34816);
    const int l15 = lane & 15, l4 = lane >> 4;
    for (int unit = vcu; unit < 68 * 8; unit += G) {
        const int bc = unit >> 3, h = unit & 7, row0 = bc * 128;
        const float lgf = -expf(decay[h]) * 1.4426950408889634f, lgb = -expf(decay[8 + h]) * 1.4426950408889634f;
        __syncthreads();
        { bf16x8 qF[8]; const bf16* qp = Q + (size_t)(row0 + 16 * wave + l15) * DM + h * 256 + 8 * l4;
#pragma unroll
          for (int kk = 0; kk < 8; ++kk) qF[kk] = *(const bf16x8*)(qp + 32 * kk);
          const int i = 16 * wave + l15;
#pragma unroll 2
          for (int jt = 0; jt < 8; ++jt) { const bf16* kp = K + (size_t)(row0 + 16 * jt + l15) * DM + h * 256 + 8 * l4; f32x4 acc = {0.f, 0.f, 0.f, 0.f};
#pragma unroll
              for (int kk = 0; kk < 8; ++kk) { const bf16x8 kF = *(const bf16x8*)(kp + 32 * kk); acc = mfma16(kF, qF[kk], acc); }
              float pv[4];
#pragma unroll
              for (int r = 0; r < 4; ++r) { const int j = 16 * jt + 4 * l4 + r; const int dd = i - j;
                  const float w = (dd > 0) ? __builtin_amdgcn_exp2f(lgf * (float)dd) : (dd < 0) ? __builtin_amdgcn_exp2f(lgb * (float)(-dd)) : 2.0f; pv[r] = acc[r] * w; }
              v2u o; o.x = pg8::cvt_pk_bf16(pv[0], pv[1]); o.y = pg8::cvt_pk_bf16(pv[2], pv[3]); *(LAS v2u*)(PL + i * 136 + 16 * jt + 4 * l4) = o; } }
        for (int ec = 0; ec < 4; ++ec) {
            __syncthreads();
            { const int q = tid >> 2, c0 = (tid & 3) * 32; const v4u* src = (const v4u*)(V + (size_t)(row0 + q) * 4096 + h * 512 + ec * 128 + c0); LAS unsigned* d = (LAS unsigned*)(vL + q * 130 + c0);
#pragma unroll
              for (int k = 0; k < 4; ++k) { const v4u x = src[k]; d[4 * k] = x.x; d[4 * k + 1] = x.y; d[4 * k + 2] = x.z; d[4 * k + 3] = x.w; } }
            __syncthreads();
            bf16x8 aF[4];
#pragma unroll
            for (int kk = 0; kk < 4; ++kk) { const LAS bf16* s = vL + (32 * kk + 8 * l4) * 130 + 16 * wave + l15;
#pragma unroll
                for (int jj = 0; jj < 8; ++jj) aF[kk][jj] = (short)s[jj * 130]; }
#pragma unroll
            for (int it = 0; it < 8; ++it) { f32x4 acc = {0.f, 0.f, 0.f, 0.f};
#pragma unroll
                for (int kk = 0; kk < 4; ++kk) { const bf16x8 bF = *(const LAS bf16x8*)(PL + (16 * it + l15) * 136 + 32 * kk + 8 * l4); acc = mfma16(aF[kk], bF, acc); }
                *(f32x4*)(OI + (size_t)(row0 + 16 * it + l15) * 4096 + h * 512 + ec * 128 + 16 * wave + 4 * l4) = acc; }
        }
    }
    __syncthreads();
}
__device__ __forceinline__ void ret_scan_phase(LAS unsigned char* lds, int tid, int lane, int wave, int vcu, int G, const bf16* Q, const bf16* K, const bf16* V, float* ORr, const float* decay) {
    LAS bf16* KL = (LAS bf16*)lds;
    LAS bf16* VL = (LAS bf16*)(lds + 67584);
    LAS bf16* SB = (LAS bf16*)(lds + 67584 + 8704);
    const int l15 = lane & 15, l4 = lane >> 4;
    for (int unit = vcu; unit < 256; unit += G) {
        const int b = unit >> 7, h = (unit >> 4) & 7, s = unit & 15;
#pragma unroll 1
        for (int dir = 0; dir < 2; ++dir) {
            const float lg2 = -expf(decay[dir * 8 + h]) * 1.4426950408889634f; const float gC = __builtin_amdgcn_exp2f(lg2 * 128.0f);
            f32x4 Sr[2][2];
#pragma unroll
            for (int a = 0; a < 2; ++a)
#pragma unroll
                for (int e = 0; e < 2; ++e) Sr[a][e] = (f32x4){0.f, 0.f, 0.f, 0.f};
#pragma unroll 1
            for (int step = 0; step < 34; ++step) {
                const int c = (dir == 0) ? step : (step < 2 ? 1 - step : 35 - step);
                const size_t row0 = (size_t)(b * 34 + c) * 128;
                __syncthreads();
#pragma unroll
                for (int a = 0; a < 2; ++a)
#pragma unroll
                    for (int e = 0; e < 2; ++e) { v2u o; o.x = pg8::cvt_pk_bf16(Sr[a][e][0], Sr[a][e][1]); o.y = pg8::cvt_pk_bf16(Sr[a][e][2], Sr[a][e][3]);
                        *(LAS v2u*)(SB + (16 * e + l15) * 264 + 16 * (2 * wave + a) + 4 * l4) = o; }
                { const int j = tid >> 2, c0 = (tid & 3) * 64; const v4u* src = (const v4u*)(K + (row0 + j) * DM + h * 256 + c0); LAS v4u* d = (LAS v4u*)(KL + j * 264 + c0);
#pragma unroll
                  for (int k = 0; k < 8; ++k) d[k] = src[k];
                  const float z = __builtin_amdgcn_exp2f(lg2 * (float)((dir == 0) ? (127 - j) : j));
                  const v4u x = *(const v4u*)(V + (row0 + j) * 4096 + h * 512 + s * 32 + (tid & 3) * 8); LAS unsigned* dv = (LAS unsigned*)(VL + j * 34 + (tid & 3) * 8);
                  dv[0] = pg8::cvt_pk_bf16(bf_lo(x.x) * z, bf_hi(x.x) * z); dv[1] = pg8::cvt_pk_bf16(bf_lo(x.y) * z, bf_hi(x.y) * z);
                  dv[2] = pg8::cvt_pk_bf16(bf_lo(x.z) * z, bf_hi(x.z) * z); dv[3] = pg8::cvt_pk_bf16(bf_lo(x.w) * z, bf_hi(x.w) * z); }
                __syncthreads();
                { bf16x8 qF[8]; const bf16* qp = Q + (row0 + 16 * wave + l15) * DM + h * 256 + 8 * l4;
#pragma unroll
                  for (int kk = 0; kk < 8; ++kk) qF[kk] = *(const bf16x8*)(qp + 32 * kk);
                  const int i = 16 * wave + l15; const float xi = __builtin_amdgcn_exp2f(lg2 * (float)((dir == 0) ? (i + 1) : (128 - i)));
#pragma unroll
                  for (int et = 0; et < 2; ++et) { f32x4 acc = {0.f, 0.f, 0.f, 0.f};
#pragma unroll
                      for (int kk = 0; kk < 8; ++kk) { const bf16x8 sF = *(const LAS bf16x8*)(SB + (16 * et + l15) * 264 + 32 * kk + 8 * l4); acc = mfma16(sF, qF[kk], acc); }
                      f32x4* op = (f32x4*)(ORr + (row0 + i) * 4096 + h * 512 + s * 32 + 16 * et + 4 * l4);
                      if (dir == 0) *op = acc * xi; else *op = *op + acc * xi; } }
#pragma unroll
                for (int a = 0; a < 2; ++a)
#pragma unroll
                    for (int e = 0; e < 2; ++e) Sr[a][e] = Sr[a][e] * gC;
#pragma unroll
                for (int kk = 0; kk < 4; ++kk) { bf16x8 kF[2], vF[2];
#pragma unroll
                    for (int a = 0; a < 2; ++a) { const LAS bf16* sp = KL + (32 * kk + 8 * l4) * 264 + 16 * (2 * wave + a) + l15;
#pragma unroll
                        for (int jj = 0; jj < 8; ++jj) kF[a][jj] = (short)sp[jj * 264]; }
#pragma unroll
                    for (int e = 0; e < 2; ++e) { const LAS bf16* sp = VL + (32 * kk + 8 * l4) * 34 + 16 * e + l15;
#pragma unroll
                        for (int jj = 0; jj < 8; ++jj) vF[e][jj] = (short)sp[jj * 34]; }
#pragma unroll
                    for (int a = 0; a < 2; ++a)
#pragma unroll
                        for (int e = 0; e < 2; ++e) Sr[a][e] = mfma16(kF[a], vF[e], Sr[a][e]); }
            }
        }
    }
    __syncthreads();
}
__device__ __forceinline__ void ret_gate_phase(int lane, int gw, int NGW, const float* OI, const float* ORr, const bf16* Gt, bf16* RO) {
    for (int r = gw; r < MALL; r += NGW) {
#pragma unroll
        for (int h = 0; h < 8; ++h) { const size_t off = (size_t)r * 4096 + h * 512 + 4 * lane;
            const f32x4 o0 = *(const f32x4*)(OI + off) + *(const f32x4*)(ORr + off), o1 = *(const f32x4*)(OI + off + 256) + *(const f32x4*)(ORr + off + 256);
            float ss = (o0.x * o0.x + o0.y * o0.y) + (o0.z * o0.z + o0.w * o0.w) + (o1.x * o1.x + o1.y * o1.y) + (o1.z * o1.z + o1.w * o1.w); ss = wave_sum(ss);
            const float rstd = 1.0f / sqrtf(ss * (1.0f / 512.0f) + EPSN);
            const v2u g0 = *(const v2u*)(Gt + off), g1 = *(const v2u*)(Gt + off + 256);
            v2u w0, w1; w0.x = pg8::cvt_pk_bf16(bf_lo(g0.x) * o0.x * rstd, bf_hi(g0.x) * o0.y * rstd); w0.y = pg8::cvt_pk_bf16(bf_lo(g0.y) * o0.z * rstd, bf_hi(g0.y) * o0.w * rstd);
            w1.x = pg8::cvt_pk_bf16(bf_lo(g1.x) * o1.x * rstd, bf_hi(g1.x) * o1.y * rstd); w1.y = pg8::cvt_pk_bf16(bf_lo(g1.y) * o1.z * rstd, bf_hi(g1.y) * o1.w * rstd);
            *(v2u*)(RO + off) = w0; *(v2u*)(RO + off + 256) = w1; }
    }
}
template <class Epi> __device__ __forceinline__ void run_gemm(int tid, LAS unsigned char* lds, int G, const bf16* A, const bf16* Bt, int N, int K, bool skipctx, const Epi& E) {
    pg8::Gemm g{A, Bt, MALL, N, K}; pg8::Order S; S.init(skipctx ? 32 : 34, N / 256, G, (int)blockIdx.x, skipctx ? 1 : 0);
    pg8::gemm_phase<Epi, pg8::Order, true, true>(tid, lds, g, S, E);
}
constexpr int N_PHASES = 2 + 8 * DEPTH + 1;

__global__ void __launch_bounds__(512, 2) fwd_kernel(Args args) {
    extern __shared__ __attribute__((aligned(16))) unsigned char lds_raw[];
    LAS unsigned char* lds = (LAS unsigned char*)lds_raw;
    volatile LAS unsigned* MISC = (volatile LAS unsigned*)(lds + MISC_OFF);
    const int tid0 = threadIdx.x;
    const int G = gridDim.x; const int bx = blockIdx.x; const int vcu = (G % 8 == 0) ? (bx % 8) * (G / 8) + bx / 8 : bx;
    const int NGW = G * 8;
    unsigned char* ws0 = args.ws;
    if (tid0 < 32) MISC[tid0] = 0u;
    LAS unsigned long long* TBL = (LAS unsigned long long*)(lds + MISC_OFF + 256);
    if (tid0 == 0) {
#define TB_ST(i) TBL[i] = (unsigned long long)(uintptr_t)args.in[i];
        TB_ST(0) TB_ST(1) TB_ST(2) TB_ST(3) TB_ST(4) TB_ST(5) TB_ST(6) TB_ST(7) TB_ST(8) TB_ST(9) TB_ST(10) TB_ST(11) TB_ST(12) TB_ST(13) TB_ST(14) TB_ST(15) TB_ST(16) TB_ST(17) TB_ST(18) TB_ST(19) TB_ST(20) TB_ST(21) TB_ST(22) TB_ST(23) TB_ST(24) TB_ST(25)
#undef TB_ST
    }
    __syncthreads();
    const int lo = args.ph_lo, hi = args.ph_hi;
    XcdBarrier bar; bar.bar = (unsigned*)(ws0 + WS_CTL) + CW_BAR; bar.x = 0; bar.st = nullptr;
    if (hi - lo > 1) bar = xcd_barrier_post((unsigned*)(ws0 + WS_CTL) + CW_BAR, MISC + 8);
#ifndef PHMASK
#define PHMASK 0xFFFFFFFFu
#endif
#define PH_BEGIN(k, kb) if (((PHMASK >> (kb)) & 1u) && lo <= (k) && (k) < hi) { int tid = tid0; asm volatile("" : "+v"(tid)); const int lane = tid & 63, wave = __builtin_amdgcn_readfirstlane(tid >> 6); const int gw = vcu * 8 + wave; \
    size_t zo = 0; asm volatile("" : "+s"(zo)); unsigned char* ws = ws0 + zo; float* X = (float*)(ws + WS_X); bf16* HN = (bf16*)(ws + WS_HN); bf16* HID = (bf16*)(ws + WS_HID); const float* MOD = (const float*)(ws + WS_MOD); unsigned char* act = ws + WS_ACT; const float* modl = MOD + (size_t)layer * 3 * 12288; (void)X; (void)HN; (void)HID; (void)act; (void)modl; (void)lane; (void)gw;
#define PH_END(k)   if ((k) + 1 < hi) xcd_barrier(bar); }

    int layer = 0;

    PH_BEGIN(0, 0) prologue_phase(TBL, ws, lds, tid, lane, wave, gw, NGW); PH_END(0)
    PH_BEGIN(1, 1) modreduce_phase(TBL, ws, vcu * 512 + tid, G * 512); PH_END(1)

#pragma unroll 1
    for (layer = 0; layer < DEPTH; ++layer) {
        const int kind = layer % 3, jj = layer / 3, pb = 2 + 8 * layer; const bool last = (layer == DEPTH - 1);
        PH_BEGIN(pb + 0, 2) norm_phase(lds, tid, lane, gw, NGW, X, HN, INP(I_NMG) + layer * DM, modl, 0, 2048, false); PH_END(pb + 0)
        size_t mixAoff, mixWoff; int mixK;
        if (kind == 0) {
#define DA_PTRS bf16 *Qd = (bf16*)act, *Kd = (bf16*)(act + A34), *Vd = (bf16*)(act + 2 * A34); float* OF = (float*)(act + 3 * A34); bf16* DAO = (bf16*)(act + 7 * A34); (void)Qd; (void)Kd; (void)Vd; (void)OF; (void)DAO;
            PH_BEGIN(pb + 1, 3) { DA_PTRS pg8::EpiQkvDa E{Qd, Kd, Vd, (const float*)(ws + WS_RCDA), (const float*)(ws + WS_RSDA)};
                run_gemm(tid, lds, G, HN, (const bf16*)(ws + WS_WQKV + (size_t)jj * 24 * MiB), 6144, 2048, false, E); } PH_END(pb + 1)
            PH_BEGIN(pb + 2, 4) { DA_PTRS da_attn_phase((char*)lds_raw, tid, vcu, G, Qd, Kd, Vd, OF, !last); } PH_END(pb + 2)
            PH_BEGIN(pb + 3, 5) { DA_PTRS da_combine_phase(lane, gw, NGW, OF, DAO, INP(I_DALAM) + jj * 512, INP(I_DASUB) + jj * 256, 0.8f - 0.6f * expf(-0.3f * (float)layer), !last); } PH_END(pb + 3)
            mixAoff = WS_ACT + 7 * A34; mixWoff = WS_WODA + (size_t)jj * 8 * MiB; mixK = 2048;
        } else if (kind == 1) {
#define SG_PTRS bf16 *Ud = (bf16*)act, *Vd = (bf16*)(act + A34), *Gd = (bf16*)(act + 2 * A34); float* VSS = (float*)(ws + WS_VSS); (void)Ud; (void)Vd; (void)Gd; (void)VSS;
            PH_BEGIN(pb + 1, 6) { SG_PTRS pg8::EpiSgIn E{Ud, Vd, VSS}; run_gemm(tid, lds, G, HN, (const bf16*)(ws + WS_WSGI), 4096, 2048, false, E); } PH_END(pb + 1)
            PH_BEGIN(pb + 2, 7) { SG_PTRS sg_phase(lds, tid, lane, wave, vcu, G, Ud, Vd, VSS, INP(I_SGWS), INP(I_SGBS), INP(I_SGVG), Gd); } PH_END(pb + 2)
            mixAoff = WS_ACT + 2 * A34; mixWoff = WS_WSGO; mixK = 2048;
        } else {
#define RT_PTRS bf16 *Qd = (bf16*)act, *Kd = (bf16*)(act + A34), *Vd = (bf16*)(act + 2 * A34), *Gt = (bf16*)(act + 4 * A34); float *OI = (float*)(act + 6 * A34), *ORr = (float*)(act + 10 * A34); bf16* RO = (bf16*)(act + 14 * A34); (void)Qd; (void)Kd; (void)Vd; (void)Gt; (void)OI; (void)ORr; (void)RO;
            PH_BEGIN(pb + 1, 8) { RT_PTRS pg8::EpiRet E{Qd, Kd, Vd, Gt, (const float*)(ws + WS_RCRT), (const float*)(ws + WS_RSRT)}; run_gemm(tid, lds, G, HN, (const bf16*)(ws + WS_WRET), 12288, 2048, false, E); } PH_END(pb + 1)
            PH_BEGIN(pb + 2, 9) { RT_PTRS ret_scan_phase(lds, tid, lane, wave, vcu, G, Qd, Kd, Vd, ORr, INP(I_RDEC));
                             ret_intra_phase(lds, tid, lane, wave, vcu, G, Qd, Kd, Vd, OI, INP(I_RDEC)); } PH_END(pb + 2)
            PH_BEGIN(pb + 3, 10) { RT_PTRS ret_gate_phase(lane, gw, NGW, OI, ORr, Gt, RO); } PH_END(pb + 3)
            mixAoff = WS_ACT + 14 * A34; mixWoff = WS_WRETO; mixK = 4096;
        }
        PH_BEGIN(pb + 4, 11) { pg8::EpiRes E{X, modl, 2 * 2048}; run_gemm(tid, lds, G, (const bf16*)(ws + mixAoff), (const bf16*)(ws + mixWoff), 2048, mixK, last, E); } PH_END(pb + 4)
        PH_BEGIN(pb + 5, 2) norm_phase(lds, tid, lane, gw, NGW, X, HN, INP(I_NFG) + layer * DM, modl, 3 * 2048, 4 * 2048, last); PH_END(pb + 5)
        PH_BEGIN(pb + 6, 12) { pg8::EpiSwiglu E{HID}; run_gemm(tid, lds, G, HN, (const bf16*)(ws + WS_WGU + (size_t)layer * 44 * MiB), 11264, 2048, last, E); } PH_END(pb + 6)
        PH_BEGIN(pb + 7, 13) { pg8::EpiRes E{X, modl, 5 * 2048}; run_gemm(tid, lds, G, HID, (const bf16*)(ws + WS_WD + (size_t)layer * 22 * MiB), 2048, FFH, last, E); } PH_END(pb + 7)
    }
    PH_BEGIN(N_PHASES - 1, 14) final_norm_phase(lane, gw, NGW, X, args.out, INP(I_FNG)); PH_END(N_PHASES - 1)
#undef PH_BEGIN
#undef PH_END
}

#ifndef ONE_LAUNCH
#define ONE_LAUNCH 1
#endif
extern "C" void kernel_launch(void* const* d_in, const int* in_sizes, int n_in, void* d_out, int out_size, void* d_ws, size_t ws_size, hipStream_t stream) {
    static int grid = 0;
    if (grid == 0) {
        if (n_in != 26 || out_size != NB * SEQ * DM || ws_size < WS_END) { fprintf(stderr, "kernel_launch: unexpected shapes (n_in %d, out %d, ws %zu < %zu)\n", n_in, out_size, ws_size, (size_t)WS_END); grid = -1; return; }
        int dev = 0, cus = 0;
        if (hipGetDevice(&dev) != hipSuccess || hipDeviceGetAttribute(&cus, hipDeviceAttributeMultiprocessorCount, dev) != hipSuccess) { grid = -1; return; }
        if (hipFuncSetAttribute((const void*)fwd_kernel, hipFuncAttributeMaxDynamicSharedMemorySize, LDS_BYTES) != hipSuccess) { fprintf(stderr, "kernel_launch: hipFuncSetAttribute failed\n"); grid = -1; return; }
        grid = cus;
    }
    if (grid < 0) return;
    (void)hipMemsetAsync((char*)d_ws + WS_CTL, 0, CTL_ZERO_BYTES, stream);
    Args a{};
    for (int i = 0; i < 26; ++i) a.in[i] = (const float*)d_in[i];
    a.out = (float*)d_out; a.ws = (unsigned char*)d_ws;
#if ONE_LAUNCH
    a.ph_lo = 0; a.ph_hi = N_PHASES;
    hipLaunchKernelGGL(fwd_kernel, dim3(grid), dim3(512), LDS_BYTES, stream, a);
#else
    for (int p = 0; p < N_PHASES; ++p) {
        if (p == 2 + 8 * 1 + 3) continue;
        a.ph_lo = p; a.ph_hi = p + 1;
        hipLaunchKernelGGL(fwd_kernel, dim3(grid), dim3(512), LDS_BYTES, stream, a);
    }
#endif
}
```

Measured before the change: 6.410 ms.

## Split-K context-row GEMM panels into slabs and restructure retention scan with separate directions

Context row panels (pm 0 and 17) of the residual GEMMs are no longer processed as ordinary tiles. They are split along K into slabs whose fp32 partials go to a new workspace region. The following norm phase reduces those partials, applies the gate and writes back into X. The aim is to balance the tail work units across CUs. The retention scan is reworked to prefetch with double buffering, use transpose LDS reads with swizzled layouts and write separate forward and backward outputs. LDS barriers become explicit waitcnt+barrier, the bf16 pack uses a builtin conversion, and debug repeat masks are added. The cost is more workspace, extra memory traffic for the slab partials, and more complex code.

```diff
diff --git a/kernel.hip b/kernel.hip
--- a/kernel.hip
+++ b/kernel.hip
@@ -18,26 +18,31 @@
 __host__ __device__ __forceinline__ void stage_rc(int b, int& R, int& C) { const int st = b / 1024, sb = b % 1024, swz = sb ^ (((sb >> 9) & 1) << 5); R = (st >> 1) * 16 + swz / 64; C = (st & 1) * 32 + (swz % 64) / 2; }
 __host__ __device__ __forceinline__ int perm32(int rho) { const int n = rho >> 4, i = rho & 15; return 8 * (i >> 2) + 4 * n + (i & 3); }
 
-struct Unit { int pm, pn; };
+struct Unit { int pm, pn, k0, nt, slab; };
 struct Gemm { const bf16_t* A; const bf16_t* Bt; int M, N, K; };
 
 
 struct Order {
-    int nM, nN, nwg, G, c, skip;
-    __device__ __forceinline__ void init(int nM_, int nN_, int G_, int c_, int skip_) { nM = nM_; nN = nN_; nwg = nM * nN; G = G_; c = c_; skip = skip_; }
+    int nM, nN, nwg, G, c, skip, ntk, S, snt;
+    __device__ __forceinline__ void init(int nM_, int nN_, int G_, int c_, int skip_, int ntk_, int S_, int snt_) { nM = nM_; nN = nN_; nwg = nM * nN; G = G_; c = c_; skip = skip_; ntk = ntk_; S = S_; snt = snt_; }
     __device__ __forceinline__ bool next(int i, Unit& u) const {
-        const long L = (long)i * G + c; if (L >= nwg) return false;
+        const long L = (long)i * G + c;
+        if (L >= nwg) {
+            const int s = (int)(L - nwg); if (s >= 2 * nN * S) return false;
+            const int cu = s / S, part = s - cu * S; u.pm = (cu >= nN) ? 17 : 0; u.pn = (cu >= nN) ? cu - nN : cu; u.k0 = part * snt; u.nt = snt; u.slab = part; return true;
+        }
         int wgid = (int)L; { const int q = nwg / NXCD, r = nwg % NXCD, xcd = wgid % NXCD, off = wgid / NXCD; wgid = (xcd < r ? xcd * (q + 1) : r * (q + 1) + (xcd - r) * q) + off; }
         const int nig = WGM * nN, gid = wgid / nig, fm = gid * WGM, gsz = (nM - fm) < WGM ? (nM - fm) : WGM;
         int pm = fm + ((wgid % nig) % gsz); u.pn = (wgid % nig) / gsz;
         if (skip) pm = pm + 1 + (pm >= 16 ? 1 : 0);
-        u.pm = pm; return true;
+        u.pm = pm; u.k0 = 0; u.nt = ntk; u.slab = -1; return true;
     }
     __device__ __forceinline__ void a_ready(const Unit&) const {}
     __device__ __forceinline__ void done(const Unit&) const {}
 };
 
-__device__ __forceinline__ unsigned cvt_pk_bf16(float lo, float hi) { unsigned r; asm volatile("v_cvt_pk_bf16_f32 %0, %1, %2" : "=v"(r) : "v"(lo), "v"(hi)); return r; }
+typedef float f32x2_t __attribute__((ext_vector_type(2))); typedef __bf16 bf16x2_t __attribute__((ext_vector_type(2)));
+__device__ __forceinline__ unsigned cvt_pk_bf16(float lo, float hi) { f32x2_t v = {lo, hi}; bf16x2_t b = __builtin_convertvector(v, bf16x2_t); return __builtin_bit_cast(unsigned, b); }
 typedef float f32x2 __attribute__((ext_vector_type(2)));
 __device__ __forceinline__ f32x2 gelu_pk(f32x2 v) {
     const f32x2 av = __builtin_elementwise_abs(v), d = av * 0.2316418882f + 1.0f;
@@ -56,15 +61,28 @@
 
 struct EpiRes {
     static constexpr bool PERM = false, AFTER_DRAIN = false;
-    float* X; const float* modl; int gofs;
+    float* X; const float* modl; int gofs; float* SL; float pscale;
     __device__ __forceinline__ void operator()(const f32x4 (&acc)[2][2][4][2], const Unit& u, int wr, int wc, int fr, int fq) const {
+        const int col0 = u.pn * BM + wc * 32 + 4 * fq;
+        if (u.slab >= 0) {
+            const int crow0 = (u.pm == 17 ? 256 : 0) + wr * 64 + fr; float* base = SL + ((size_t)u.slab * 512 + crow0) * DM + col0;
+#pragma unroll
+            for (int ai = 0; ai < 2; ++ai)
+#pragma unroll
+                for (int m = 0; m < 4; ++m) { float* rowp = base + (size_t)(ai * HALF + m * 16) * DM;
+#pragma unroll
+                    for (int bj = 0; bj < 2; ++bj)
+#pragma unroll
+                        for (int n = 0; n < 2; ++n) *(f32x4*)(rowp + bj * HALF + n * 16) = acc[ai][bj][m][n]; }
+            return;
+        }
         const float* gate = modl + cvec_of_panel(u.pm) * 12288 + gofs;
-        const int row0 = u.pm * BM + wr * 64 + fr, col0 = u.pn * BM + wc * 32 + 4 * fq;
+        const int row0 = u.pm * BM + wr * 64 + fr;
         f32x4 gv[2][2];
 #pragma unroll
         for (int bj = 0; bj < 2; ++bj)
 #pragma unroll
-            for (int n = 0; n < 2; ++n) gv[bj][n] = *(const f32x4*)(gate + col0 + bj * HALF + n * 16);
+            for (int n = 0; n < 2; ++n) gv[bj][n] = *(const f32x4*)(gate + col0 + bj * HALF + n * 16) * pscale;
 #pragma unroll
         for (int ai = 0; ai < 2; ++ai)
 #pragma unroll
@@ -172,7 +190,7 @@
 template <class Epi, class Sched, bool ALIGN_EPI = false, bool SP2 = false>
 __device__ __forceinline__ void gemm_phase(const int tid, PG8_LAS unsigned char* lds, const Gemm g, const Sched& S, const Epi& E) {
     const int wid = __builtin_amdgcn_readfirstlane(tid >> 6), lane = tid & 63, wr = wid >> 2, wc = wid & 3, fr = lane & 15, fq = lane >> 4;
-    const int K = g.K, nt = K / BK;
+    const int K = g.K;
     unsigned voffA[2], voffB[2];
 #pragma unroll
     for (int i = 0; i < 2; ++i) { int R, C; stage_rc(tid * 16 + i * 8192, R, C); const int Rb = Epi::PERM ? ((R & ~31) + perm32(R & 31)) : R;
@@ -206,7 +224,8 @@
 #pragma unroll
                 for (int n = 0; n < 2; ++n) acc[a][b][m][n] = (f32x4){0.f, 0.f, 0.f, 0.f};
     bf16x8 At[4][2], B0[2][2], B1[2][2];
-    const char* cA = (const char*)g.A + (size_t)cur.pm * tstep; const char* cB = (const char*)g.Bt + (size_t)cur.pn * tstep;
+    const char* cA = (const char*)g.A + (size_t)cur.pm * tstep + (size_t)cur.k0 * kstep; const char* cB = (const char*)g.Bt + (size_t)cur.pn * tstep + (size_t)cur.k0 * kstep;
+    int nt = cur.nt;
     S.a_ready(cur);
     if constexpr (SP2) {
         PG8_STAGE(PG8_SB(0, 0), cB, voffB); PG8_STAGE(PG8_SB(0, 1), cB + hstep, voffB); PG8_STAGE(PG8_SA(0, 0), cA, voffA); PG8_STAGE(PG8_SA(0, 1), cA + hstep, voffA);
@@ -223,7 +242,7 @@
     }
     for (;;) {
         const bool has_next = S.next(ui + 1, nxt);
-        const char* nA = has_next ? (const char*)g.A + (size_t)nxt.pm * tstep : cA; const char* nB = has_next ? (const char*)g.Bt + (size_t)nxt.pn * tstep : cB;
+        const char* nA = has_next ? (const char*)g.A + (size_t)nxt.pm * tstep + (size_t)nxt.k0 * kstep : cA; const char* nB = has_next ? (const char*)g.Bt + (size_t)nxt.pn * tstep + (size_t)nxt.k0 * kstep : cB;
         for (int t = 0; t < nt; t += 2) {
             const bool last = (t == nt - 2);
             const char* a1 = cA + (size_t)(t + 1) * kstep;
@@ -269,7 +288,7 @@
                 for (int m = 0; m < 4; ++m)
 #pragma unroll
                     for (int n = 0; n < 2; ++n) acc[a][b][m][n] = (f32x4){0.f, 0.f, 0.f, 0.f};
-        cur = nxt; cA = nA; cB = nB; ++ui;
+        cur = nxt; cA = nA; cB = nB; nt = nxt.nt; ++ui;
         if constexpr (ALIGN_EPI) { if (wr == 1) PG8_BAR; }
     }
     PG8_WAIT_V(0);
@@ -435,6 +454,7 @@
 typedef GAS unsigned gu32;
 #define RLX_AGENT __ATOMIC_RELAXED, __HIP_MEMORY_SCOPE_AGENT
 #define LDS_WAIT() asm volatile("s_waitcnt lgkmcnt(0)" ::: "memory")
+#define LDS_BARRIER() do { asm volatile("s_waitcnt lgkmcnt(0)" ::: "memory"); __builtin_amdgcn_s_barrier(); asm volatile("" ::: "memory"); } while (0)
 #define VM_WAIT() asm volatile("s_waitcnt vmcnt(0)" ::: "memory")
 __device__ __forceinline__ unsigned f2bf(float f) { unsigned u = __builtin_bit_cast(unsigned, f); return (u + 0x7fffu + ((u >> 16) & 1u)) >> 16; }
 __device__ __forceinline__ unsigned pk2(float lo, float hi) { return f2bf(lo) | (f2bf(hi) << 16); }
@@ -452,6 +472,11 @@
     return (const float*)(const GAS float*)(uintptr_t)(((unsigned long long)hi << 32) | lo);
 }
 #define INP(i) in_ptr(TBL, i)
+
+typedef short v4i16_t __attribute__((ext_vector_type(4)));
+__device__ __forceinline__ v4i16_t lds_tr(const LAS unsigned char* p) { return __builtin_amdgcn_ds_read_tr16_b64_v4i16((LAS v4i16_t*)p); }
+__device__ __forceinline__ bf16x8 cat8(v4i16_t lo, v4i16_t hi) { return __builtin_shufflevector(lo, hi, 0, 1, 2, 3, 4, 5, 6, 7); }
+__device__ __forceinline__ int imgb_off(int row, int ch) { return 256 * row + 16 * (ch ^ (((row & 3) << 2) | ((row >> 2) & 3))); }
 
 #define XB_TMO      128
 #define XB_XCNT(j)  (256  + 64 * (j))
@@ -537,7 +562,8 @@
 constexpr size_t WS_HN = 500 * MiB;
 constexpr size_t WS_HID = 534 * MiB;
 constexpr size_t WS_ACT = 628 * MiB;
-constexpr size_t WS_END = 1172 * MiB;
+constexpr size_t WS_SLAB = 1308 * MiB;
+constexpr size_t WS_END = 1352 * MiB;
 constexpr size_t A34 = 34 * MiB;
 constexpr int CW_BAR = 4096;
 
@@ -663,17 +689,26 @@
         *(f32x4*)(MOD + e) = s;
     }
 }
-__device__ __forceinline__ void norm_phase(LAS unsigned char* lds, int tid, int lane, int gw, int NGW, const float* X, bf16* HN, const float* gain, const float* modl, int sofs, int cofs, bool skipctx) {
+__device__ __forceinline__ void norm_phase(LAS unsigned char* lds, int tid, int lane, int gw, int NGW, float* X, bf16* HN, const float* gain, const float* modl, int sofs, int cofs, bool skipctx, const float* SL, int nslab, const float* sgate) {
     LAS float* A = (LAS float*)lds; LAS float* Bv = A + 3 * 2048;
     for (int idx = tid; idx < 3 * 2048; idx += 512) { const int j = idx >> 11, c = idx & 2047; A[idx] = gain[c] * (1.0f + modl[j * 12288 + cofs + c]); Bv[idx] = modl[j * 12288 + sofs + c]; }
     __syncthreads();
     for (int r = gw; r < MALL; r += NGW) {
         const int b = r / TB, i = r - b * TB, jv = (i < CTXL) ? 2 : b;
         if (skipctx && jv == 2) continue;
-        const float* xr = X + (size_t)r * DM + 4 * lane;
+        float* xr = X + (size_t)r * DM + 4 * lane;
         f32x4 v[8]; float ss = 0.f;
 #pragma unroll
-        for (int j = 0; j < 8; ++j) { v[j] = *(const f32x4*)(xr + 256 * j); ss += (v[j].x * v[j].x + v[j].y * v[j].y) + (v[j].z * v[j].z + v[j].w * v[j].w); }
+        for (int j = 0; j < 8; ++j) v[j] = *(const f32x4*)(xr + 256 * j);
+        if (jv == 2 && nslab > 0) {
+            const float* sl = SL + (size_t)(b * CTXL + i) * DM + 4 * lane;
+#pragma unroll
+            for (int j = 0; j < 8; ++j) { f32x4 t = {0.f, 0.f, 0.f, 0.f};
+                for (int s = 0; s < nslab; ++s) t += *(const f32x4*)(sl + (size_t)s * 512 * DM + 256 * j);
+                v[j] += t * *(const f32x4*)(sgate + 256 * j + 4 * lane); *(f32x4*)(xr + 256 * j) = v[j]; }
+        }
+#pragma unroll
+        for (int j = 0; j < 8; ++j) ss += (v[j].x * v[j].x + v[j].y * v[j].y) + (v[j].z * v[j].z + v[j].w * v[j].w);
         ss = wave_sum(ss); const float rstd = 1.0f / sqrtf(ss * (1.0f / 2048.0f) + EPSN);
         const LAS float* Aj = A + jv * 2048 + 4 * lane; const LAS float* Bj = Bv + jv * 2048 + 4 * lane;
         bf16* hr = HN + (size_t)r * DM + 4 * lane;
@@ -735,7 +770,7 @@
     const int l15 = lane & 15, l4 = lane >> 4;
     for (int unit = vcu; unit < 68 * 16; unit += G) {
         const int ci = unit >> 4, g = unit & 15, row0 = ci * 128;
-        __syncthreads();
+        LDS_BARRIER();
         if (tid < 128) { const float* p = VSS + (size_t)(row0 + tid) * 32; float s = 0.f;
 #pragma unroll
             for (int k = 0; k < 32; ++k) s += p[k];
@@ -743,13 +778,13 @@
         { const int q = tid >> 2, c0 = (tid & 3) * 32; const v4u* src = (const v4u*)(V + (size_t)(row0 + q) * DM + g * 128 + c0); LAS unsigned* d = (LAS unsigned*)(vL + q * 130 + c0);
 #pragma unroll
           for (int k = 0; k < 4; ++k) { const v4u x = src[k]; d[4 * k] = x.x; d[4 * k + 1] = x.y; d[4 * k + 2] = x.z; d[4 * k + 3] = x.w; } }
-        __syncthreads();
+        LDS_BARRIER();
         { const int p = tid >> 2, q0 = (tid & 3) * 32; const float* src = w_s + ((size_t)g * 128 + p) * 128 + q0;
 #pragma unroll
           for (int k = 0; k < 4; ++k) { const f32x4 a = *(const f32x4*)(src + 8 * k), b = *(const f32x4*)(src + 8 * k + 4); const LAS float* r8 = rs + q0 + 8 * k;
               const f32x4 ra = *(const LAS f32x4*)r8, rb = *(const LAS f32x4*)(r8 + 4);
               *(LAS v4u*)(wL + p * 136 + q0 + 8 * k) = pg8::pack8(a * ra, b * rb); } }
-        __syncthreads();
+        LDS_BARRIER();
         bf16x8 aF[4];
 #pragma unroll
         for (int kk = 0; kk < 4; ++kk) { const LAS bf16* s = vL + (32 * kk + 8 * l4) * 130 + 16 * wave + l15;
@@ -775,7 +810,7 @@
     for (int unit = vcu; unit < 68 * 8; unit += G) {
         const int bc = unit >> 3, h = unit & 7, row0 = bc * 128;
         const float lgf = -expf(decay[h]) * 1.4426950408889634f, lgb = -expf(decay[8 + h]) * 1.4426950408889634f;
-        __syncthreads();
+        LDS_BARRIER();
         { bf16x8 qF[8]; const bf16* qp = Q + (size_t)(row0 + 16 * wave + l15) * DM + h * 256 + 8 * l4;
 #pragma unroll
           for (int kk = 0; kk < 8; ++kk) qF[kk] = *(const bf16x8*)(qp + 32 * kk);
@@ -790,11 +825,11 @@
                   const float w = (dd > 0) ? __builtin_amdgcn_exp2f(lgf * (float)dd) : (dd < 0) ? __builtin_amdgcn_exp2f(lgb * (float)(-dd)) : 2.0f; pv[r] = acc[r] * w; }
               v2u o; o.x = pg8::cvt_pk_bf16(pv[0], pv[1]); o.y = pg8::cvt_pk_bf16(pv[2], pv[3]); *(LAS v2u*)(PL + i * 136 + 16 * jt + 4 * l4) = o; } }
         for (int ec = 0; ec < 4; ++ec) {
-            __syncthreads();
+            LDS_BARRIER();
             { const int q = tid >> 2, c0 = (tid & 3) * 32; const v4u* src = (const v4u*)(V + (size_t)(row0 + q) * 4096 + h * 512 + ec * 128 + c0); LAS unsigned* d = (LAS unsigned*)(vL + q * 130 + c0);
 #pragma unroll
               for (int k = 0; k < 4; ++k) { const v4u x = src[k]; d[4 * k] = x.x; d[4 * k + 1] = x.y; d[4 * k + 2] = x.z; d[4 * k + 3] = x.w; } }
-            __syncthreads();
+            LDS_BARRIER();
             bf16x8 aF[4];
 #pragma unroll
             for (int kk = 0; kk < 4; ++kk) { const LAS bf16* s = vL + (32 * kk + 8 * l4) * 130 + 16 * wave + l15;
@@ -809,77 +844,81 @@
     }
     __syncthreads();
 }
-__device__ __forceinline__ void ret_scan_phase(LAS unsigned char* lds, int tid, int lane, int wave, int vcu, int G, const bf16* Q, const bf16* K, const bf16* V, float* ORr, const float* decay) {
-    LAS bf16* KL = (LAS bf16*)lds;
-    LAS bf16* VL = (LAS bf16*)(lds + 67584);
-    LAS bf16* SB = (LAS bf16*)(lds + 67584 + 8704);
+__device__ __forceinline__ int ret_chunk_of(int dir, int step) { return (dir == 0) ? step : (step < 2 ? 1 - step : 35 - step); }
+#define RCH(dir_, step_) (probe ? ((step_) & 1) : ret_chunk_of((dir_), (step_)))
+struct RsRegs { bf16x8 q[8]; };
+__device__ __forceinline__ void ret_scan_phase(LAS unsigned char* lds, int tid, int lane, int wave, int vcu, int G, const bf16* Q, const bf16* K, const bf16* V, float* ORf, float* ORb, const float* decay, const int probe = 0) {
+    LAS unsigned char* KL = lds;
+    LAS unsigned char* VL = lds + 65536;
+    LAS bf16* SB = (LAS bf16*)(lds + 65536 + 9216);
     const int l15 = lane & 15, l4 = lane >> 4;
+    const int tj = tid >> 2, tc = tid & 3, ti = 16 * wave + l15;
+    const int tq = l15 >> 2, tp = l15 & 3;
+    int klw[8];
+#pragma unroll
+    for (int k = 0; k < 8; ++k) klw[k] = (tc >> 1) * 32768 + imgb_off(tj, (tc & 1) * 8 + k);
+    int klr[2][2], vlr[2][2];
+#pragma unroll
+    for (int a = 0; a < 2; ++a)
+#pragma unroll
+        for (int t = 0; t < 2; ++t) { const int dt = 2 * wave + a;
+            klr[a][t] = (dt >> 3) * 32768 + imgb_off(8 * l4 + 4 * t + tq, 2 * (dt & 7) + (tp >> 1)) + 8 * (tp & 1);
+            vlr[a][t] = (8 * l4 + 4 * t + tq) * 72 + (16 * a + 4 * tp) * 2; }
     for (int unit = vcu; unit < 256; unit += G) {
         const int b = unit >> 7, h = (unit >> 4) & 7, s = unit & 15;
 #pragma unroll 1
         for (int dir = 0; dir < 2; ++dir) {
             const float lg2 = -expf(decay[dir * 8 + h]) * 1.4426950408889634f; const float gC = __builtin_amdgcn_exp2f(lg2 * 128.0f);
+            const float zeta = __builtin_amdgcn_exp2f(lg2 * (float)((dir == 0) ? (127 - tj) : tj));
+            const float xi = __builtin_amdgcn_exp2f(lg2 * (float)((dir == 0) ? (ti + 1) : (128 - ti)));
             f32x4 Sr[2][2];
 #pragma unroll
             for (int a = 0; a < 2; ++a)
 #pragma unroll
                 for (int e = 0; e < 2; ++e) Sr[a][e] = (f32x4){0.f, 0.f, 0.f, 0.f};
+            RsRegs RA, RB; v4u pk[8], pv;
+            float* ORd = (dir == 0) ? ORf : ORb;
+#define RS_LOAD(R_, step_) do { const size_t r0_ = (size_t)(b * 34 + RCH(dir, (step_))) * 128; \
+                const v4u* ks_ = (const v4u*)(K + (r0_ + tj) * DM + h * 256 + tc * 64); _Pragma("unroll") for (int k_ = 0; k_ < 8; ++k_) pk[k_] = ks_[k_]; \
+                pv = *(const v4u*)(V + (r0_ + tj) * 4096 + h * 512 + s * 32 + tc * 8); \
+                const bf16* qp_ = Q + (r0_ + ti) * DM + h * 256 + 8 * l4; _Pragma("unroll") for (int k_ = 0; k_ < 8; ++k_) R_.q[k_] = *(const bf16x8*)(qp_ + 32 * k_); } while (0)
+#define RS_STEP(C_, N_, step_) do { \
+                const size_t row0 = (size_t)(b * 34 + RCH(dir, (step_))) * 128; \
+                LDS_BARRIER(); \
+                _Pragma("unroll") for (int a = 0; a < 2; ++a) _Pragma("unroll") for (int e = 0; e < 2; ++e) { v2u o; o.x = pg8::cvt_pk_bf16(Sr[a][e][0], Sr[a][e][1]); o.y = pg8::cvt_pk_bf16(Sr[a][e][2], Sr[a][e][3]); \
+                        *(LAS v2u*)(SB + (16 * e + l15) * 264 + 16 * (2 * wave + a) + 4 * l4) = o; } \
+                { _Pragma("unroll") for (int k = 0; k < 8; ++k) *(LAS v4u*)(KL + klw[k]) = pk[k]; \
+                  LAS v2u* dv = (LAS v2u*)(VL + tj * 72 + tc * 16); v2u w0, w1; \
+                  w0.x = pg8::cvt_pk_bf16(bf_lo(pv.x) * zeta, bf_hi(pv.x) * zeta); w0.y = pg8::cvt_pk_bf16(bf_lo(pv.y) * zeta, bf_hi(pv.y) * zeta); \
+                  w1.x = pg8::cvt_pk_bf16(bf_lo(pv.z) * zeta, bf_hi(pv.z) * zeta); w1.y = pg8::cvt_pk_bf16(bf_lo(pv.w) * zeta, bf_hi(pv.w) * zeta); dv[0] = w0; dv[1] = w1; } \
+                if ((step_) + 1 < 34 && probe < 2) RS_LOAD(N_, (step_) + 1); \
+                LDS_BARRIER(); \
+                { f32x4 ac0 = {0.f, 0.f, 0.f, 0.f}, ac1 = ac0; \
+                  _Pragma("unroll") for (int kh = 0; kh < 2; ++kh) { bf16x8 sF[2][4]; \
+                    _Pragma("unroll") for (int et = 0; et < 2; ++et) _Pragma("unroll") for (int kk = 0; kk < 4; ++kk) sF[et][kk] = *(const LAS bf16x8*)(SB + (16 * et + l15) * 264 + 32 * (4 * kh + kk) + 8 * l4); \
+                    _Pragma("unroll") for (int kk = 0; kk < 4; ++kk) { ac0 = mfma16(sF[0][kk], C_.q[4 * kh + kk], ac0); ac1 = mfma16(sF[1][kk], C_.q[4 * kh + kk], ac1); } } \
+                  float* op = ORd + (row0 + ti) * 4096 + h * 512 + s * 32 + 4 * l4; \
+                  *(f32x4*)op = ac0 * xi; *(f32x4*)(op + 16) = ac1 * xi; } \
+                _Pragma("unroll") for (int a = 0; a < 2; ++a) _Pragma("unroll") for (int e = 0; e < 2; ++e) Sr[a][e] = Sr[a][e] * gC; \
+                _Pragma("unroll") for (int kk = 0; kk < 4; ++kk) { bf16x8 kF[2], vF[2]; \
+                    _Pragma("unroll") for (int a = 0; a < 2; ++a) kF[a] = cat8(lds_tr(KL + klr[a][0] + 8192 * kk), lds_tr(KL + klr[a][1] + 8192 * kk)); \
+                    _Pragma("unroll") for (int e = 0; e < 2; ++e) vF[e] = cat8(lds_tr(VL + vlr[e][0] + 2304 * kk), lds_tr(VL + vlr[e][1] + 2304 * kk)); \
+                  _Pragma("unroll") for (int a = 0; a < 2; ++a) _Pragma("unroll") for (int e = 0; e < 2; ++e) Sr[a][e] = mfma16(kF[a], vF[e], Sr[a][e]); } \
+            } while (0)
+            RS_LOAD(RA, 0); if (probe >= 2) { RS_LOAD(RB, 1); }
 #pragma unroll 1
-            for (int step = 0; step < 34; ++step) {
-                const int c = (dir == 0) ? step : (step < 2 ? 1 - step : 35 - step);
-                const size_t row0 = (size_t)(b * 34 + c) * 128;
-                __syncthreads();
-#pragma unroll
-                for (int a = 0; a < 2; ++a)
-#pragma unroll
-                    for (int e = 0; e < 2; ++e) { v2u o; o.x = pg8::cvt_pk_bf16(Sr[a][e][0], Sr[a][e][1]); o.y = pg8::cvt_pk_bf16(Sr[a][e][2], Sr[a][e][3]);
-                        *(LAS v2u*)(SB + (16 * e + l15) * 264 + 16 * (2 * wave + a) + 4 * l4) = o; }
-                { const int j = tid >> 2, c0 = (tid & 3) * 64; const v4u* src = (const v4u*)(K + (row0 + j) * DM + h * 256 + c0); LAS v4u* d = (LAS v4u*)(KL + j * 264 + c0);
-#pragma unroll
-                  for (int k = 0; k < 8; ++k) d[k] = src[k];
-                  const float z = __builtin_amdgcn_exp2f(lg2 * (float)((dir == 0) ? (127 - j) : j));
-                  const v4u x = *(const v4u*)(V + (row0 + j) * 4096 + h * 512 + s * 32 + (tid & 3) * 8); LAS unsigned* dv = (LAS unsigned*)(VL + j * 34 + (tid & 3) * 8);
-                  dv[0] = pg8::cvt_pk_bf16(bf_lo(x.x) * z, bf_hi(x.x) * z); dv[1] = pg8::cvt_pk_bf16(bf_lo(x.y) * z, bf_hi(x.y) * z);
-                  dv[2] = pg8::cvt_pk_bf16(bf_lo(x.z) * z, bf_hi(x.z) * z); dv[3] = pg8::cvt_pk_bf16(bf_lo(x.w) * z, bf_hi(x.w) * z); }
-                __syncthreads();
-                { bf16x8 qF[8]; const bf16* qp = Q + (row0 + 16 * wave + l15) * DM + h * 256 + 8 * l4;
-#pragma unroll
-                  for (int kk = 0; kk < 8; ++kk) qF[kk] = *(const bf16x8*)(qp + 32 * kk);
-                  const int i = 16 * wave + l15; const float xi = __builtin_amdgcn_exp2f(lg2 * (float)((dir == 0) ? (i + 1) : (128 - i)));
-#pragma unroll
-                  for (int et = 0; et < 2; ++et) { f32x4 acc = {0.f, 0.f, 0.f, 0.f};
-#pragma unroll
-                      for (int kk = 0; kk < 8; ++kk) { const bf16x8 sF = *(const LAS bf16x8*)(SB + (16 * et + l15) * 264 + 32 * kk + 8 * l4); acc = mfma16(sF, qF[kk], acc); }
-                      f32x4* op = (f32x4*)(ORr + (row0 + i) * 4096 + h * 512 + s * 32 + 16 * et + 4 * l4);
-                      if (dir == 0) *op = acc * xi; else *op = *op + acc * xi; } }
-#pragma unroll
-                for (int a = 0; a < 2; ++a)
-#pragma unroll
-                    for (int e = 0; e < 2; ++e) Sr[a][e] = Sr[a][e] * gC;
-#pragma unroll
-                for (int kk = 0; kk < 4; ++kk) { bf16x8 kF[2], vF[2];
-#pragma unroll
-                    for (int a = 0; a < 2; ++a) { const LAS bf16* sp = KL + (32 * kk + 8 * l4) * 264 + 16 * (2 * wave + a) + l15;
-#pragma unroll
-                        for (int jj = 0; jj < 8; ++jj) kF[a][jj] = (short)sp[jj * 264]; }
-#pragma unroll
-                    for (int e = 0; e < 2; ++e) { const LAS bf16* sp = VL + (32 * kk + 8 * l4) * 34 + 16 * e + l15;
-#pragma unroll
-                        for (int jj = 0; jj < 8; ++jj) vF[e][jj] = (short)sp[jj * 34]; }
-#pragma unroll
-                    for (int a = 0; a < 2; ++a)
-#pragma unroll
-                        for (int e = 0; e < 2; ++e) Sr[a][e] = mfma16(kF[a], vF[e], Sr[a][e]); }
-            }
+            for (int step = 0; step < 34; step += 2) { RS_STEP(RA, RB, step); RS_STEP(RB, RA, step + 1); }
+#undef RS_STEP
+#undef RS_LOAD
         }
     }
     __syncthreads();
 }
-__device__ __forceinline__ void ret_gate_phase(int lane, int gw, int NGW, const float* OI, const float* ORr, const bf16* Gt, bf16* RO) {
+__device__ __forceinline__ void ret_gate_phase(int lane, int gw, int NGW, const float* OI, const float* ORf, const float* ORb, const bf16* Gt, bf16* RO) {
     for (int r = gw; r < MALL; r += NGW) {
 #pragma unroll
         for (int h = 0; h < 8; ++h) { const size_t off = (size_t)r * 4096 + h * 512 + 4 * lane;
-            const f32x4 o0 = *(const f32x4*)(OI + off) + *(const f32x4*)(ORr + off), o1 = *(const f32x4*)(OI + off + 256) + *(const f32x4*)(ORr + off + 256);
+            const f32x4 o0 = *(const f32x4*)(OI + off) + *(const f32x4*)(ORf + off) + *(const f32x4*)(ORb + off), o1 = *(const f32x4*)(OI + off + 256) + *(const f32x4*)(ORf + off + 256) + *(const f32x4*)(ORb + off + 256);
             float ss = (o0.x * o0.x + o0.y * o0.y) + (o0.z * o0.z + o0.w * o0.w) + (o1.x * o1.x + o1.y * o1.y) + (o1.z * o1.z + o1.w * o1.w); ss = wave_sum(ss);
             const float rstd = 1.0f / sqrtf(ss * (1.0f / 512.0f) + EPSN);
             const v2u g0 = *(const v2u*)(Gt + off), g1 = *(const v2u*)(Gt + off + 256);
@@ -888,8 +927,8 @@
             *(v2u*)(RO + off) = w0; *(v2u*)(RO + off + 256) = w1; }
     }
 }
-template <class Epi> __device__ __forceinline__ void run_gemm(int tid, LAS unsigned char* lds, int G, const bf16* A, const bf16* Bt, int N, int K, bool skipctx, const Epi& E) {
-    pg8::Gemm g{A, Bt, MALL, N, K}; pg8::Order S; S.init(skipctx ? 32 : 34, N / 256, G, (int)blockIdx.x, skipctx ? 1 : 0);
+template <class Epi> __device__ __forceinline__ void run_gemm(int tid, LAS unsigned char* lds, int G, const bf16* A, const bf16* Bt, int N, int K, bool skipctx, const Epi& E, int splitS = 0, int snt = 0) {
+    pg8::Gemm g{A, Bt, MALL, N, K}; pg8::Order S; S.init((skipctx || splitS) ? 32 : 34, N / 256, G, (int)blockIdx.x, (skipctx || splitS) ? 1 : 0, K / 64, splitS, snt);
     pg8::gemm_phase<Epi, pg8::Order, true, true>(tid, lds, g, S, E);
 }
 constexpr int N_PHASES = 2 + 8 * DEPTH + 1;
@@ -916,9 +955,12 @@
 #ifndef PHMASK
 #define PHMASK 0xFFFFFFFFu
 #endif
-#define PH_BEGIN(k, kb) if (((PHMASK >> (kb)) & 1u) && lo <= (k) && (k) < hi) { int tid = tid0; asm volatile("" : "+v"(tid)); const int lane = tid & 63, wave = __builtin_amdgcn_readfirstlane(tid >> 6); const int gw = vcu * 8 + wave; \
+#ifndef DBLMASK
+#define DBLMASK 0u
+#endif
+#define PH_BEGIN(k, kb) if (((PHMASK >> (kb)) & 1u) && lo <= (k) && (k) < hi) { for (int rep_ = 0; rep_ < ((((DBLMASK) >> (kb)) & 1u) ? 2 : 1); ++rep_) { int tid = tid0; asm volatile("" : "+v"(tid)); const int lane = tid & 63, wave = __builtin_amdgcn_readfirstlane(tid >> 6); const int gw = vcu * 8 + wave; \
     size_t zo = 0; asm volatile("" : "+s"(zo)); unsigned char* ws = ws0 + zo; float* X = (float*)(ws + WS_X); bf16* HN = (bf16*)(ws + WS_HN); bf16* HID = (bf16*)(ws + WS_HID); const float* MOD = (const float*)(ws + WS_MOD); unsigned char* act = ws + WS_ACT; const float* modl = MOD + (size_t)layer * 3 * 12288; (void)X; (void)HN; (void)HID; (void)act; (void)modl; (void)lane; (void)gw;
-#define PH_END(k)   if ((k) + 1 < hi) xcd_barrier(bar); }
+#define PH_END(k)   } if ((k) + 1 < hi) xcd_barrier(bar); }
 
     int layer = 0;
 
@@ -928,7 +970,7 @@
 #pragma unroll 1
     for (layer = 0; layer < DEPTH; ++layer) {
         const int kind = layer % 3, jj = layer / 3, pb = 2 + 8 * layer; const bool last = (layer == DEPTH - 1);
-        PH_BEGIN(pb + 0, 2) norm_phase(lds, tid, lane, gw, NGW, X, HN, INP(I_NMG) + layer * DM, modl, 0, 2048, false); PH_END(pb + 0)
+        PH_BEGIN(pb + 0, 2) norm_phase(lds, tid, lane, gw, NGW, X, HN, INP(I_NMG) + layer * DM, modl, 0, 2048, false, (const float*)(ws + WS_SLAB), layer > 0 ? 11 : 0, modl - 3 * 12288 + 2 * 12288 + 5 * 2048); PH_END(pb + 0)
         size_t mixAoff, mixWoff; int mixK;
         if (kind == 0) {
 #define DA_PTRS bf16 *Qd = (bf16*)act, *Kd = (bf16*)(act + A34), *Vd = (bf16*)(act + 2 * A34); float* OF = (float*)(act + 3 * A34); bf16* DAO = (bf16*)(act + 7 * A34); (void)Qd; (void)Kd; (void)Vd; (void)OF; (void)DAO;
@@ -943,17 +985,20 @@
             PH_BEGIN(pb + 2, 7) { SG_PTRS sg_phase(lds, tid, lane, wave, vcu, G, Ud, Vd, VSS, INP(I_SGWS), INP(I_SGBS), INP(I_SGVG), Gd); } PH_END(pb + 2)
             mixAoff = WS_ACT + 2 * A34; mixWoff = WS_WSGO; mixK = 2048;
         } else {
-#define RT_PTRS bf16 *Qd = (bf16*)act, *Kd = (bf16*)(act + A34), *Vd = (bf16*)(act + 2 * A34), *Gt = (bf16*)(act + 4 * A34); float *OI = (float*)(act + 6 * A34), *ORr = (float*)(act + 10 * A34); bf16* RO = (bf16*)(act + 14 * A34); (void)Qd; (void)Kd; (void)Vd; (void)Gt; (void)OI; (void)ORr; (void)RO;
+#define RT_PTRS bf16 *Qd = (bf16*)act, *Kd = (bf16*)(act + A34), *Vd = (bf16*)(act + 2 * A34), *Gt = (bf16*)(act + 4 * A34); float *OI = (float*)(act + 6 * A34), *ORf = (float*)(act + 10 * A34), *ORb = (float*)(act + 16 * A34); bf16* RO = (bf16*)(act + 14 * A34); (void)Qd; (void)Kd; (void)Vd; (void)Gt; (void)OI; (void)ORf; (void)ORb; (void)RO;
             PH_BEGIN(pb + 1, 8) { RT_PTRS pg8::EpiRet E{Qd, Kd, Vd, Gt, (const float*)(ws + WS_RCRT), (const float*)(ws + WS_RSRT)}; run_gemm(tid, lds, G, HN, (const bf16*)(ws + WS_WRET), 12288, 2048, false, E); } PH_END(pb + 1)
-            PH_BEGIN(pb + 2, 9) { RT_PTRS ret_scan_phase(lds, tid, lane, wave, vcu, G, Qd, Kd, Vd, ORr, INP(I_RDEC));
-                             ret_intra_phase(lds, tid, lane, wave, vcu, G, Qd, Kd, Vd, OI, INP(I_RDEC)); } PH_END(pb + 2)
-            PH_BEGIN(pb + 3, 10) { RT_PTRS ret_gate_phase(lane, gw, NGW, OI, ORr, Gt, RO); } PH_END(pb + 3)
+            PH_BEGIN(pb + 2, 9) { RT_PTRS ret_scan_phase(lds, tid, lane, wave, vcu, G, Qd, Kd, Vd, ORf, ORb, INP(I_RDEC));
+#if defined(SCANPROBE)
+                             ret_scan_phase(lds, tid, lane, wave, vcu, G, Qd, Kd, Vd, (float*)HID, (float*)HID, INP(I_RDEC), SCANPROBE);
+#endif
+                             for (int rp2 = 0; rp2 < (((DBLMASK >> 15) & 1u) ? 2 : 1); ++rp2) ret_intra_phase(lds, tid, lane, wave, vcu, G, Qd, Kd, Vd, OI, INP(I_RDEC)); } PH_END(pb + 2)
+            PH_BEGIN(pb + 3, 10) { RT_PTRS ret_gate_phase(lane, gw, NGW, OI, ORf, ORb, Gt, RO); } PH_END(pb + 3)
             mixAoff = WS_ACT + 14 * A34; mixWoff = WS_WRETO; mixK = 4096;
         }
-        PH_BEGIN(pb + 4, 11) { pg8::EpiRes E{X, modl, 2 * 2048}; run_gemm(tid, lds, G, (const bf16*)(ws + mixAoff), (const bf16*)(ws + mixWoff), 2048, mixK, last, E); } PH_END(pb + 4)
-        PH_BEGIN(pb + 5, 2) norm_phase(lds, tid, lane, gw, NGW, X, HN, INP(I_NFG) + layer * DM, modl, 3 * 2048, 4 * 2048, last); PH_END(pb + 5)
+        PH_BEGIN(pb + 4, 11) { pg8::EpiRes E{X, modl, 2 * 2048, (float*)(ws + WS_SLAB), rep_ == 0 ? 1.0f : 0.0f}; run_gemm(tid, lds, G, (const bf16*)(ws + mixAoff), (const bf16*)(ws + mixWoff), 2048, mixK, last, E, last ? 0 : 8, mixK / 512); } PH_END(pb + 4)
+        PH_BEGIN(pb + 5, 2) norm_phase(lds, tid, lane, gw, NGW, X, HN, INP(I_NFG) + layer * DM, modl, 3 * 2048, 4 * 2048, last, (const float*)(ws + WS_SLAB), last ? 0 : 8, modl + 2 * 12288 + 2 * 2048); PH_END(pb + 5)
         PH_BEGIN(pb + 6, 12) { pg8::EpiSwiglu E{HID}; run_gemm(tid, lds, G, HN, (const bf16*)(ws + WS_WGU + (size_t)layer * 44 * MiB), 11264, 2048, last, E); } PH_END(pb + 6)
-        PH_BEGIN(pb + 7, 13) { pg8::EpiRes E{X, modl, 5 * 2048}; run_gemm(tid, lds, G, HID, (const bf16*)(ws + WS_WD + (size_t)layer * 22 * MiB), 2048, FFH, last, E); } PH_END(pb + 7)
+        PH_BEGIN(pb + 7, 13) { pg8::EpiRes E{X, modl, 5 * 2048, (float*)(ws + WS_SLAB), rep_ == 0 ? 1.0f : 0.0f}; run_gemm(tid, lds, G, HID, (const bf16*)(ws + WS_WD + (size_t)layer * 22 * MiB), 2048, FFH, last, E, last ? 0 : 11, 8); } PH_END(pb + 7)
     }
     PH_BEGIN(N_PHASES - 1, 14) final_norm_phase(lane, gw, NGW, X, args.out, INP(I_FNG)); PH_END(N_PHASES - 1)
 #undef PH_BEGIN
```

Measured after the change: 6.176 ms. 1.04x faster.
